# Performance work log

Hardware: AMD Instinct MI355X
Metric: run time of the kernel (lower is better)

Reference implementation:

```python
"""Hybrid parallel-branch backbone block for a flow-matching generator over latent tokens.

Inputs: x (BATCH, SEQ, D_MODEL) noisy latent tokens on a GRID_W-wide grid (row = t // GRID_W,
col = t % GRID_W); c (BATCH, D_MODEL) conditioning vector; ctx (BATCH, CTX_LEN, D_MODEL) context
tokens run as an un-noised prefix through the same layer weights; c_ctx (D_MODEL,) learned
modulation vector for context tokens. Output: (BATCH, SEQ, D_MODEL) latent stream after DEPTH
layers and a final RMSNorm.

Each layer: adaLN(SiLU(c)) -> RMSNorm+modulate -> ONE combined input projection partitioned into
four parallel branches [bidirectional Mamba-2 SSD | multi-scale pooling | short gated conv |
bidirectional multi-scale retention] -> per-branch projection to D_MODEL, per-channel sigmoid
gates from the normalised input, sum -> one output projection -> gated residual; then
RMSNorm+modulate -> gated ConvFFN -> gated residual.
"""
import math
import jax, jax.numpy as jnp
from jax import lax
import numpy as np

D_MODEL = 2048
BATCH = 4
SEQ = 4096
DEPTH = 4

GRID_W = 64
CTX_LEN = 256
EPS = 1e-6
CONV_K = 3
CHUNK = 128
N_BRANCH = 4
BRANCH_WIDTH = D_MODEL // 2
SSD_INNER = BRANCH_WIDTH
SSD_HEAD_DIM = 64
SSD_HEADS = SSD_INNER // SSD_HEAD_DIM
SSD_GROUPS = 4
SSD_STATE = 128
SSD_CONV_CH = SSD_INNER + 2 * SSD_GROUPS * SSD_STATE
POOL_WIDTH = BRANCH_WIDTH
POOL_WINDOWS = (2, 4, 8, 16)
N_POOL = len(POOL_WINDOWS)
POOL_GROUP = POOL_WIDTH // N_POOL
SC_WIDTH = BRANCH_WIDTH
RET_V = BRANCH_WIDTH
RET_HEADS = 8
RET_V_HEAD = RET_V // RET_HEADS
RET_K_HEAD = RET_V_HEAD // 2
RET_QK = RET_HEADS * RET_K_HEAD
ROPE_BASE = 10000.0
D_FF = 256 * ((8 * D_MODEL // 3 + 255) // 256)
SPLIT_SIZES = (SSD_INNER, SSD_CONV_CH, SSD_HEADS, POOL_WIDTH, SC_WIDTH, SC_WIDTH, SC_WIDTH,
               RET_QK, RET_QK, RET_V, RET_V)
IN_COLS = sum(SPLIT_SIZES)
SPLIT_OFFSETS = tuple(int(o) for o in np.cumsum(SPLIT_SIZES)[:-1])


def rmsnorm(x, w):
    xf = x.astype(jnp.float32)
    y = xf * lax.rsqrt(jnp.mean(jnp.square(xf), axis=-1, keepdims=True) + EPS)
    return (y * w).astype(x.dtype)


def head_layernorm(y):
    yf = y.astype(jnp.float32)
    mu = jnp.mean(yf, axis=-1, keepdims=True)
    var = jnp.mean(jnp.square(yf - mu), axis=-1, keepdims=True)
    return ((yf - mu) * lax.rsqrt(var + EPS)).astype(y.dtype)


def modulate(h, shift, scale):
    return h * (1.0 + scale) + shift


def dwconv_centered(u, w):
    k_taps = w.shape[0]
    pad = k_taps // 2
    n = u.shape[1]
    up = jnp.pad(u, ((0, 0), (pad, pad), (0, 0)))
    y = up[:, 0:n] * w[0]
    for j in range(1, k_taps):
        y = y + up[:, j:j + n] * w[j]
    return y


def chunked_scan(q, k, v, log_a, h0):
    '''Chunkwise linear recurrence h_t = exp(a_t) h_{t-1} + k_t^T v_t, y_t = q_t h_t.
    q, k: (B, L, H, N); v: (B, L, H, P); log_a: (B, L, H) (<= 0); h0: (B, H, N, P).
    Returns y (B, L, H, P) and final state (B, H, N, P).'''
    bsz, n, nh, dn = q.shape
    dp = v.shape[-1]
    nc = n // CHUNK
    f32 = jnp.float32
    qc = q.astype(f32).reshape(bsz, nc, CHUNK, nh, dn)
    kc = k.astype(f32).reshape(bsz, nc, CHUNK, nh, dn)
    vc = v.astype(f32).reshape(bsz, nc, CHUNK, nh, dp)
    cum = jnp.cumsum(log_a.astype(f32).reshape(bsz, nc, CHUNK, nh), axis=2)
    causal = jnp.tril(jnp.ones((CHUNK, CHUNK), dtype=bool))[None, None, :, :, None]
    seg = cum[:, :, :, None, :] - cum[:, :, None, :, :]
    decay = jnp.exp(jnp.where(causal, seg, -jnp.inf))
    scores = jnp.einsum('bcihn,bcjhn->bcijh', qc, kc) * decay
    y_intra = jnp.einsum('bcijh,bcjhp->bcihp', scores, vc)
    last = cum[:, :, -1:, :]
    w_in = jnp.exp(last - cum)
    states = jnp.einsum('bcjhn,bcjhp->bchnp', kc * w_in[..., None], vc)
    chunk_decay = jnp.exp(last[:, :, 0, :])

    def step(h, inp):
        s, d = inp
        return h * d[:, :, None, None] + s, h

    h_final, h_enter = lax.scan(step, h0.astype(f32),
                                (jnp.moveaxis(states, 1, 0), jnp.moveaxis(chunk_decay, 1, 0)))
    h_enter = jnp.moveaxis(h_enter, 0, 1)
    y_inter = jnp.einsum('bcihn,bchnp->bcihp', qc, h_enter) * jnp.exp(cum)[..., None]
    y = (y_intra + y_inter).reshape(bsz, n, nh, dp)
    return y.astype(q.dtype), h_final


def bidir_scan(q, k, v_f, v_b, la_f, la_b, h0_f, h0_b):
    y_f, h_f = chunked_scan(q, k, v_f, la_f, h0_f)
    fl = lambda a: jnp.flip(a, axis=1)
    y_b, h_b = chunked_scan(fl(q), fl(k), fl(v_b), fl(la_b), h0_b)
    return y_f + fl(y_b), h_f, h_b


def axial_rope(t, rows):
    dh = t.shape[-1]
    half = dh // 2
    quarter = half // 2
    f32 = jnp.float32
    row = jnp.repeat(jnp.arange(rows), GRID_W).astype(f32)
    col = jnp.tile(jnp.arange(GRID_W), rows).astype(f32)
    inv = ROPE_BASE ** (-jnp.arange(quarter, dtype=f32) / quarter)

    def rot(xp, pos):
        ang = pos[:, None] * inv[None, :]
        cos = jnp.cos(ang)[None, :, None, :]
        sin = jnp.sin(ang)[None, :, None, :]
        x1 = xp[..., :quarter].astype(f32)
        x2 = xp[..., quarter:].astype(f32)
        return jnp.concatenate([x1 * cos - x2 * sin, x1 * sin + x2 * cos], axis=-1)

    return jnp.concatenate([rot(t[..., :half], row), rot(t[..., half:], col)], axis=-1).astype(t.dtype)


def multiscale_pool(u, pool_w, pool_scale):
    bsz, n, _ = u.shape
    f32 = jnp.float32
    g = u.reshape(bsz, n, N_POOL, POOL_GROUP).astype(f32)
    cs = jnp.pad(jnp.cumsum(g, axis=1), ((0, 0), (1, 0), (0, 0), (0, 0)))
    t = jnp.arange(n)
    means = []
    for gi, win in enumerate(POOL_WINDOWS):
        lo = jnp.clip(t - win // 2, 0, n)
        hi = jnp.clip(t - win // 2 + win, 0, n)
        csg = cs[:, :, gi]
        s = csg[:, hi] - csg[:, lo]
        means.append(s / (hi - lo).astype(f32)[None, :, None])
    pooled = (jnp.stack(means, axis=2) - g).astype(u.dtype)
    y = jnp.einsum('blgc,gcd->blgd', pooled, pool_w)
    return y.reshape(bsz, n, POOL_WIDTH) * pool_scale


def stream_features(h, lp, rows):
    bsz, n, _ = h.shape
    f32 = jnp.float32
    u = h @ lp['w_in']
    z, xbc, dt_raw, pool_in, sc_b, sc_c, sc_x, rq, rk, rv, rg = jnp.split(u, SPLIT_OFFSETS, axis=-1)
    xbc = jax.nn.silu(dwconv_centered(xbc, lp['ssd_conv_w']) + lp['ssd_conv_b'])
    xs, bm, cm = jnp.split(xbc, (SSD_INNER, SSD_INNER + SSD_GROUPS * SSD_STATE), axis=-1)
    xh = xs.reshape(bsz, n, SSD_HEADS, SSD_HEAD_DIM)
    rep = SSD_HEADS // SSD_GROUPS
    bm = jnp.repeat(bm.reshape(bsz, n, SSD_GROUPS, SSD_STATE), rep, axis=2)
    cm = jnp.repeat(cm.reshape(bsz, n, SSD_GROUPS, SSD_STATE), rep, axis=2)
    dt = jax.nn.softplus(dt_raw.astype(f32)[:, :, None, :] + lp['ssd_dt_bias'].astype(f32))
    a = -jnp.exp(lp['ssd_a_log'].astype(f32))
    la = dt * a
    v = xh[:, :, None] * dt[..., None]
    ssd = (cm, bm, v[:, :, 0], v[:, :, 1], la[:, :, 0], la[:, :, 1])
    q = rq.reshape(bsz, n, RET_HEADS, RET_K_HEAD) * (RET_K_HEAD ** -0.5)
    k = rk.reshape(bsz, n, RET_HEADS, RET_K_HEAD)
    if rows is not None:
        q = axial_rope(q, rows)
        k = axial_rope(k, rows)
    vr = rv.reshape(bsz, n, RET_HEADS, RET_V_HEAD)
    la_r = jnp.broadcast_to(jax.nn.log_sigmoid(lp['ret_decay_logit'].astype(f32)), (bsz, n, 2, RET_HEADS))
    ret = (q, k, vr, vr, la_r[:, :, 0], la_r[:, :, 1])
    return dict(ssd=ssd, ret=ret, xh=xh, z=z, pool_in=pool_in, sc=(sc_b, sc_c, sc_x), rg=rg)


def mixer_out(h, f, y_ssd_scan, y_ret_scan, lp):
    bsz, n, _ = h.shape
    y = (y_ssd_scan + f['xh'] * lp['ssd_d'][:, None]).reshape(bsz, n, SSD_INNER)
    y_ssd = rmsnorm(y * jax.nn.silu(f['z']), lp['ssd_norm_w'])
    y_pool = multiscale_pool(f['pool_in'], lp['pool_w'], lp['pool_scale'])
    sc_b, sc_c, sc_x = f['sc']
    y_sc = sc_b * dwconv_centered(sc_c * sc_x, lp['sconv_w'])
    y_ret = jax.nn.silu(f['rg']) * head_layernorm(y_ret_scan).reshape(bsz, n, RET_V)
    merged = None
    for i, yb in enumerate((y_ssd, y_pool, y_sc, y_ret)):
        gate = jax.nn.sigmoid(h @ lp['w_gate'][i] + lp['b_gate'][i])
        term = gate * (yb @ lp['w_branch'][i])
        merged = term if merged is None else merged + term
    return merged @ lp['w_o']


def conv_ffn(h, lp):
    u = dwconv_centered(h @ lp['ffn_up'], lp['ffn_conv_w']) + lp['ffn_conv_b']
    a, b = jnp.split(u, 2, axis=-1)
    return (jax.nn.silu(a) * b) @ lp['ffn_down']


def setup_inputs(seed: int = 0) -> dict:
    key = jax.random.key(seed)
    k = jax.random.split(key, 28)
    f32 = jnp.float32
    L, D = DEPTH, D_MODEL

    def nrm(kk, shape, scale):
        return jax.random.normal(kk, shape, f32) * scale

    def gain(kk, shape):
        return 1.0 + nrm(kk, shape, 0.02)

    dt0 = jnp.exp(jax.random.uniform(k[11], (L, 2, SSD_HEADS), f32, math.log(1e-3), math.log(1e-1)))
    gam = 1.0 - jnp.exp2(-(5.0 + jnp.arange(RET_HEADS, dtype=f32)))
    gam_logit = jnp.log(gam) - jnp.log1p(-gam)
    return {
        'x': nrm(k[0], (BATCH, SEQ, D), 1.0),
        'c': nrm(k[1], (BATCH, D), 1.0),
        'ctx': nrm(k[2], (BATCH, CTX_LEN, D), 1.0),
        'c_ctx': nrm(k[3], (D,), 1.0),
        'w_mod': nrm(k[4], (L, D, 6 * D), 0.5 * D ** -0.5),
        'b_mod': nrm(k[5], (L, 6 * D), 0.01),
        'norm1_w': gain(k[6], (L, D)),
        'w_in': nrm(k[7], (L, D, IN_COLS), D ** -0.5),
        'ssd_conv_w': nrm(k[8], (L, CONV_K, SSD_CONV_CH), CONV_K ** -0.5),
        'ssd_conv_b': nrm(k[9], (L, SSD_CONV_CH), 0.01),
        'ssd_a_log': jnp.log(jax.random.uniform(k[10], (L, 2, SSD_HEADS), f32, 1.0, 16.0)),
        'ssd_dt_bias': dt0 + jnp.log(-jnp.expm1(-dt0)),
        'ssd_d': 1.0 + nrm(k[12], (L, SSD_HEADS), 0.1),
        'ssd_norm_w': gain(k[13], (L, SSD_INNER)),
        'pool_w': nrm(k[14], (L, N_POOL, POOL_GROUP, POOL_GROUP), POOL_GROUP ** -0.5),
        'pool_scale': gain(k[15], (L, POOL_WIDTH)),
        'sconv_w': nrm(k[16], (L, CONV_K, SC_WIDTH), CONV_K ** -0.5),
        'ret_decay_logit': jnp.broadcast_to(gam_logit, (L, 2, RET_HEADS)) + nrm(k[17], (L, 2, RET_HEADS), 0.05),
        'w_branch': nrm(k[18], (L, N_BRANCH, BRANCH_WIDTH, D), BRANCH_WIDTH ** -0.5),
        'w_gate': nrm(k[19], (L, N_BRANCH, D, D), D ** -0.5),
        'b_gate': nrm(k[20], (L, N_BRANCH, D), 0.01),
        'w_o': nrm(k[21], (L, D, D), D ** -0.5),
        'norm2_w': gain(k[22], (L, D)),
        'ffn_up': nrm(k[23], (L, D, 2 * D_FF), D ** -0.5),
        'ffn_conv_w': nrm(k[24], (L, CONV_K, 2 * D_FF), CONV_K ** -0.5),
        'ffn_conv_b': nrm(k[25], (L, 2 * D_FF), 0.01),
        'ffn_down': nrm(k[26], (L, D_FF, D), D_FF ** -0.5),
        'final_norm_w': gain(k[27], (D,)),
    }


def reference(x, c, ctx, c_ctx, w_mod, b_mod, norm1_w, w_in, ssd_conv_w, ssd_conv_b, ssd_a_log,
              ssd_dt_bias, ssd_d, ssd_norm_w, pool_w, pool_scale, sconv_w, ret_decay_logit,
              w_branch, w_gate, b_gate, w_o, norm2_w, ffn_up, ffn_conv_w, ffn_conv_b, ffn_down,
              final_norm_w):
    bsz, n_lat, _ = x.shape
    rows = n_lat // GRID_W
    xl, xc = x, ctx
    ssd0 = jnp.zeros((bsz, SSD_HEADS, SSD_STATE, SSD_HEAD_DIM), jnp.float32)
    ret0 = jnp.zeros((bsz, RET_HEADS, RET_K_HEAD, RET_V_HEAD), jnp.float32)
    for l in range(DEPTH):
        lp = dict(w_in=w_in[l], ssd_conv_w=ssd_conv_w[l], ssd_conv_b=ssd_conv_b[l],
                  ssd_a_log=ssd_a_log[l], ssd_dt_bias=ssd_dt_bias[l], ssd_d=ssd_d[l],
                  ssd_norm_w=ssd_norm_w[l], pool_w=pool_w[l], pool_scale=pool_scale[l],
                  sconv_w=sconv_w[l], ret_decay_logit=ret_decay_logit[l], w_branch=w_branch[l],
                  w_gate=w_gate[l], b_gate=b_gate[l], w_o=w_o[l], ffn_up=ffn_up[l],
                  ffn_conv_w=ffn_conv_w[l], ffn_conv_b=ffn_conv_b[l], ffn_down=ffn_down[l])
        sh1, sc1, g1, sh2, sc2, g2 = jnp.split((jax.nn.silu(c) @ w_mod[l] + b_mod[l])[:, None, :], 6, axis=-1)
        csh1, csc1, cg1, csh2, csc2, cg2 = jnp.split(jax.nn.silu(c_ctx) @ w_mod[l] + b_mod[l], 6, axis=-1)
        hl = modulate(rmsnorm(xl, norm1_w[l]), sh1, sc1)
        hc = modulate(rmsnorm(xc, norm1_w[l]), csh1, csc1)
        fl = stream_features(hl, lp, rows)
        fc = stream_features(hc, lp, None)
        yc_ssd, hf_ssd, hb_ssd = bidir_scan(*fc['ssd'], ssd0, ssd0)
        yc_ret, hf_ret, hb_ret = bidir_scan(*fc['ret'], ret0, ret0)
        yl_ssd, _, _ = bidir_scan(*fl['ssd'], hf_ssd, hb_ssd)
        yl_ret, _, _ = bidir_scan(*fl['ret'], hf_ret, hb_ret)
        xl = xl + g1 * mixer_out(hl, fl, yl_ssd, yl_ret, lp)
        xl = xl + g2 * conv_ffn(modulate(rmsnorm(xl, norm2_w[l]), sh2, sc2), lp)
        if l < DEPTH - 1:
            xc = xc + cg1 * mixer_out(hc, fc, yc_ssd, yc_ret, lp)
            xc = xc + cg2 * conv_ffn(modulate(rmsnorm(xc, norm2_w[l]), csh2, csc2), lp)
    return rmsnorm(xl, final_norm_w)
```

## Files before the change

### kernel.hip

```cpp
#include <hip/hip_runtime.h>
#include <cstdio>
#include <cstdint>

#ifndef MK_PER_PHASE
#define MK_PER_PHASE 0
#endif

namespace pg8 {
#define PG8_LAS __attribute__((address_space(3)))
typedef unsigned short bf16_t;
typedef short bf16x8 __attribute__((ext_vector_type(8)));
typedef float f32x4 __attribute__((ext_vector_type(4)));
typedef unsigned u32x4 __attribute__((ext_vector_type(4)));
constexpr int BM = 256, BK = 64, HALF = 128, HTB = HALF * BK * 2, STAGE_BYTES = 8 * HTB, NXCD = 8, WGM = 8;

__host__ __device__ __forceinline__ int lds_byte(int r, int c) { const int st = (r >> 4) * 2 + (c >> 5), rr = r & 15, cc = c & 31, ob = rr * 64 + cc * 2; return st * 1024 + (ob ^ (((ob >> 9) & 1) << 5)); }
__host__ __device__ __forceinline__ void stage_rc(int b, int& R, int& C) { const int st = b / 1024, sb = b % 1024, swz = sb ^ (((sb >> 9) & 1) << 5); R = (st >> 1) * 16 + swz / 64; C = (st & 1) * 32 + (swz % 64) / 2; }
__host__ __device__ __forceinline__ int perm32(int rho) { const int n = rho >> 4, i = rho & 15; return 8 * (i >> 2) + 4 * n + (i & 3); }

struct Unit { int pm, pn, sub; };
struct Gemm { const char* A; const char* B; size_t a_tile, a_pn, a_sub, b_tile, b_sub; int lda, ldb, K; size_t kstepA = (size_t)(BK * 2); };

template <int NSUB> struct TileOrder {
    int nM, nN, nwg, G, c, wgm;
    __device__ __forceinline__ void init(int nM_, int nN_, int G_, int c_, int wgm_ = 4) { nM = nM_; nN = nN_; nwg = nM * nN; G = G_; c = c_; wgm = wgm_; }
    __device__ __forceinline__ bool next(int i, Unit& u) const {
        const int sub = i % NSUB; const long L = (long)(i / NSUB) * G + c; if (L >= nwg) return false;
        int wgid = (int)L; { const int q = nwg / NXCD, r = nwg % NXCD, xcd = wgid % NXCD, off = wgid / NXCD; wgid = (xcd < r ? xcd * (q + 1) : r * (q + 1) + (xcd - r) * q) + off; }
        const int nig = wgm * nN, gid = wgid / nig, fm = gid * wgm, gsz = (nM - fm) < wgm ? (nM - fm) : wgm;
        u.pm = fm + ((wgid % nig) % gsz); u.pn = (wgid % nig) / gsz; u.sub = sub; return true;
    }
};

template <int NSUB> struct SplitOrder {
    int nM, nN, pm0, G, c;
    __device__ __forceinline__ void init(int nM_, int nN_, int pm0_, int G_, int c_) { nM = nM_; nN = nN_; pm0 = pm0_; G = G_; c = c_; }
    __device__ __forceinline__ bool next(int i, Unit& u) const {
        const int j = i * G + c; if (j >= nM * nN * NSUB) return false;
        const int tile = j / NSUB; u.sub = j % NSUB; u.pm = pm0 + tile / nN; u.pn = tile % nN; return true;
    }
};
typedef __bf16 bf16x2_t __attribute__((ext_vector_type(2)));
typedef float f32x2_t __attribute__((ext_vector_type(2)));
__device__ __forceinline__ unsigned cvt_pk_bf16(float lo, float hi) { const f32x2_t v = {lo, hi}; return __builtin_bit_cast(unsigned, __builtin_convertvector(v, bf16x2_t)); }

template <class Epi, class Sched>
__device__ __forceinline__ void gemm_phase(PG8_LAS unsigned char* lds, const Gemm g, const Sched& S, const Epi& E) {
    int tid_ = threadIdx.x; asm volatile("" : "+v"(tid_));
    const int tid = tid_, wid = __builtin_amdgcn_readfirstlane(tid >> 6), lane = tid & 63, wr = wid >> 2, wc = wid & 3, fr = lane & 15, fq = lane >> 4;
    const int K = g.K, nt = K / BK;
    unsigned voffA[2], voffB[2];
#pragma unroll
    for (int i = 0; i < 2; ++i) { int R, C; stage_rc(tid * 16 + i * 8192, R, C); const int Rb = Epi::PERM ? ((R & ~31) + perm32(R & 31)) : R;
        voffA[i] = (unsigned)(R * g.lda + C) * 2u; voffB[i] = (unsigned)(Rb * g.ldb + C) * 2u; }
    const size_t kstep = (size_t)(BK * 2), kstepA = g.kstepA;
    const size_t hstepA = (size_t)HALF * g.lda * 2, hstepB = (size_t)HALF * g.ldb * 2;
    const unsigned ldsw = (unsigned)wid * 1024u;
    const int aoff = lds_byte(wr * 64 + fr, fq * 8), boff = lds_byte(wc * 32 + fr, fq * 8);
#define PG8_SA(b, h) (((b) * 2 + (h)) * HTB)
#define PG8_SB(b, h) ((4 + (b) * 2 + (h)) * HTB)
#define PG8_STAGE(bufoff, gbase, voff) do { _Pragma("unroll") for (int _i = 0; _i < 2; ++_i) \
        __builtin_amdgcn_global_load_lds((const unsigned*)((const char*)(gbase) + (voff)[_i]), (PG8_LAS unsigned*)(lds + (bufoff) + ldsw + _i * 8192), 16, 0, 0); } while (0)
#define PG8_LDA(dst, b, h) do { _Pragma("unroll") for (int m = 0; m < 4; ++m) _Pragma("unroll") for (int k = 0; k < 2; ++k) dst[m][k] = *(const PG8_LAS bf16x8*)(lds + PG8_SA(b, h) + aoff + m * 2048 + k * 1024); } while (0)
#define PG8_LDB(dst, b, h) do { _Pragma("unroll") for (int n = 0; n < 2; ++n) _Pragma("unroll") for (int k = 0; k < 2; ++k) dst[n][k] = *(const PG8_LAS bf16x8*)(lds + PG8_SB(b, h) + boff + n * 2048 + k * 1024); } while (0)
#define PG8_MMA(ai, bj, At, Bt) do { __builtin_amdgcn_s_setprio(1); _Pragma("unroll") for (int m = 0; m < 4; ++m) _Pragma("unroll") for (int n = 0; n < 2; ++n) _Pragma("unroll") for (int k = 0; k < 2; ++k) \
        acc[ai][bj][m][n] = __builtin_amdgcn_mfma_f32_16x16x32_bf16(Bt[n][k], At[m][k], acc[ai][bj][m][n], 0, 0, 0); __builtin_amdgcn_s_setprio(0); } while (0)
#define PG8_WAIT_V(n) asm volatile("s_waitcnt vmcnt(" #n ")" ::: "memory")
#define PG8_WAIT_L(n) asm volatile("s_waitcnt lgkmcnt(" #n ")" ::: "memory")
#define PG8_BAR __builtin_amdgcn_s_barrier()
#define PG8_SCHED __builtin_amdgcn_sched_barrier(0)
    Unit cur, nxt; int ui = 0;
    if (!S.next(0, cur)) return;
    f32x4 acc[2][2][4][2];
#pragma unroll
    for (int a = 0; a < 2; ++a)
#pragma unroll
        for (int b = 0; b < 2; ++b)
#pragma unroll
            for (int m = 0; m < 4; ++m)
#pragma unroll
                for (int n = 0; n < 2; ++n) acc[a][b][m][n] = (f32x4){0.f, 0.f, 0.f, 0.f};
    bf16x8 At[4][2], B0[2][2], B1[2][2];
    const char* cA = g.A + (size_t)cur.pm * g.a_tile + (size_t)cur.pn * g.a_pn + (size_t)cur.sub * g.a_sub;
    const char* cB = g.B + (size_t)cur.pn * g.b_tile + (size_t)cur.sub * g.b_sub;
    PG8_STAGE(PG8_SB(0, 0), cB, voffB); PG8_STAGE(PG8_SB(0, 1), cB + hstepB, voffB); PG8_STAGE(PG8_SA(0, 0), cA, voffA); PG8_STAGE(PG8_SA(0, 1), cA + hstepA, voffA);
    if (wr == 1) PG8_BAR;
    PG8_WAIT_V(2); PG8_BAR;
    PG8_STAGE(PG8_SB(1, 0), cB + kstep, voffB); PG8_STAGE(PG8_SA(1, 0), cA + kstepA, voffA); PG8_STAGE(PG8_SB(1, 1), cB + hstepB + kstep, voffB);
    PG8_WAIT_V(6); PG8_BAR;
    for (;;) {
        const bool has_next = S.next(ui + 1, nxt);
        const char* nA = has_next ? g.A + (size_t)nxt.pm * g.a_tile + (size_t)nxt.pn * g.a_pn + (size_t)nxt.sub * g.a_sub : cA;
        const char* nB = has_next ? g.B + (size_t)nxt.pn * g.b_tile + (size_t)nxt.sub * g.b_sub : cB;
        for (int t = 0; t < nt; t += 2) {
            const bool last = (t == nt - 2);
            const char* a1 = cA + (size_t)(t + 1) * kstepA;
            const char* a2 = last ? nA : cA + (size_t)(t + 2) * kstepA; const char* b2 = last ? nB : cB + (size_t)(t + 2) * kstep;
            const char* a3 = a2 + kstepA; const char* b3 = b2 + kstep;
            PG8_LDB(B0, 0, 0); PG8_LDB(B1, 0, 1); PG8_SCHED; PG8_LDA(At, 0, 0); PG8_STAGE(PG8_SA(1, 1), a1 + hstepA, voffA);
            PG8_WAIT_V(8); PG8_WAIT_L(0); PG8_BAR; PG8_MMA(0, 0, At, B0); PG8_MMA(0, 1, At, B1); PG8_BAR; PG8_SCHED;
            PG8_LDA(At, 0, 1); PG8_STAGE(PG8_SB(0, 0), b2, voffB); PG8_STAGE(PG8_SB(0, 1), b2 + hstepB, voffB); PG8_STAGE(PG8_SA(0, 0), a2, voffA);
            PG8_WAIT_V(8); PG8_WAIT_L(0); PG8_BAR; PG8_MMA(1, 0, At, B0); PG8_MMA(1, 1, At, B1); PG8_BAR; PG8_SCHED;
            PG8_LDB(B0, 1, 0); PG8_LDB(B1, 1, 1); PG8_SCHED; PG8_LDA(At, 1, 0); PG8_STAGE(PG8_SA(0, 1), a2 + hstepA, voffA);
            PG8_WAIT_V(8); PG8_WAIT_L(0); PG8_BAR; PG8_MMA(0, 0, At, B0); PG8_MMA(0, 1, At, B1); PG8_BAR; PG8_SCHED;
            PG8_LDA(At, 1, 1); PG8_STAGE(PG8_SB(1, 0), b3, voffB); PG8_STAGE(PG8_SB(1, 1), b3 + hstepB, voffB); PG8_STAGE(PG8_SA(1, 0), a3, voffA);
            PG8_WAIT_V(8); PG8_WAIT_L(0); PG8_BAR; PG8_MMA(1, 0, At, B0); PG8_MMA(1, 1, At, B1); PG8_BAR; PG8_SCHED;
        }
        if (wr == 0) PG8_BAR;
        bool zero_acc = true;
        int fr2 = fr, fq2 = fq; asm volatile("" : "+v"(fr2), "+v"(fq2));
        if constexpr (Epi::CHAIN) zero_acc = E(acc, cur, wr, wc, fr2, fq2); else E(acc, cur, wr, wc, fr2, fq2);
        if (!has_next) break;
        if (zero_acc) {
#pragma unroll
        for (int a = 0; a < 2; ++a)
#pragma unroll
            for (int b = 0; b < 2; ++b)
#pragma unroll
                for (int m = 0; m < 4; ++m)
#pragma unroll
                    for (int n = 0; n < 2; ++n) acc[a][b][m][n] = (f32x4){0.f, 0.f, 0.f, 0.f};
        }
        cur = nxt; cA = nA; cB = nB; ++ui;
        if (wr == 1) PG8_BAR;
    }
    PG8_WAIT_V(0);
    PG8_BAR;
#undef PG8_SA
#undef PG8_SB
#undef PG8_STAGE
#undef PG8_LDA
#undef PG8_LDB
#undef PG8_MMA
#undef PG8_WAIT_V
#undef PG8_WAIT_L
#undef PG8_BAR
#undef PG8_SCHED
}
}

constexpr int NWAVES = 8;
constexpr int D = 2048, NB = 4, SEQ = 4096, CTX = 256, DEPTH = 4;
constexpr int ML = NB * SEQ;
constexpr int MC = NB * CTX;
constexpr int M = ML + MC;
constexpr int UC = 10240;
constexpr int NIG = 10496 + 8192;
constexpr int DFF = 5632, UPC = 2 * DFF;
constexpr int IN_COLS = 10256;
constexpr float EPS = 1e-6f;
constexpr int U_Z = 0, U_XBC = 1024, U_POOL = 3072, U_SCB = 4096, U_SCC = 5120, U_SCX = 6144, U_RQ = 7168, U_RK = 7680, U_RV = 8192, U_RG = 9216;

constexpr size_t MiB = 1u << 20;
constexpr size_t WS_CTL = 0, CTL_ZERO_BYTES = 128 * 1024;
constexpr size_t WS_MOD = 1 * MiB;
constexpr size_t WS_ROPE = WS_MOD + (size_t)DEPTH * 5 * 12288 * 4;
constexpr size_t WS_X = 2 * MiB;
constexpr size_t WS_H = WS_X + 136 * MiB;
constexpr size_t WS_WIG = WS_H + 68 * MiB;
constexpr size_t WS_WB = WS_WIG + 73 * MiB;
constexpr size_t WS_WO = WS_WB + 16 * MiB;
constexpr size_t WS_WUP = WS_WO + 8 * MiB;
constexpr size_t WS_WDN = WS_WUP + 44 * MiB;
constexpr size_t WS_WPOOL = WS_WDN + 22 * MiB;
constexpr size_t W_SPAN = WS_WPOOL + 1 * MiB - WS_WIG;
constexpr size_t WS_U = WS_WIG + 2 * W_SPAN;
constexpr size_t WS_DT = WS_U + 340 * MiB;
constexpr size_t WS_G = WS_DT + 2 * MiB;
constexpr size_t WS_UP = WS_U;
constexpr size_t WS_CUMA = WS_G + 140 * MiB;
constexpr size_t WS_DTA = WS_CUMA + 4 * MiB;
constexpr size_t WS_PART = WS_G + 152 * MiB;
constexpr size_t WS_XBCA = WS_G + 272 * MiB;
constexpr size_t WS_RQK = WS_XBCA + 68 * MiB;
constexpr size_t WS_YS = WS_RQK + 34 * MiB;
constexpr size_t WS_YB = WS_YS + 136 * MiB;
constexpr size_t WS_POOLED = WS_YB + 136 * MiB;
constexpr size_t WS_MERGED = WS_POOLED + 34 * MiB;
constexpr size_t WS_MRG32 = WS_XBCA;
constexpr size_t WS_ACT = WS_XBCA;
constexpr size_t WS_END = WS_MERGED + 68 * MiB;
static_assert(WS_UP + (size_t)M * UPC * 2 <= WS_XBCA, "UP overlay");
static_assert(WS_DTA + 4 * MiB <= WS_PART && WS_PART + 32 * MiB <= WS_XBCA, "PART");
static_assert(WS_UP + (size_t)M * UPC * 2 <= WS_CUMA && WS_DTA + 4 * MiB <= WS_XBCA && (size_t)2 * 16 * M * 4 <= 4 * MiB, "cum/dt arrays");
static_assert(WS_ACT + (size_t)M * DFF * 2 <= WS_YB, "ACT overlay");
static_assert(WS_MRG32 + (size_t)M * D * 4 <= WS_YS + 34 * MiB, "MRG32 overlay");
static_assert(WS_ROPE + 8192 <= WS_X, "mod/rope");
__host__ __device__ __forceinline__ size_t yb_off(int row, int col) { return (size_t)(row >> 8) * (256 * 1024) + (size_t)(col >> 6) * (256 * 64) + (size_t)((row & 255) * 64 + (col & 63)); }
constexpr size_t YS_STRIDE = (size_t)M * 1024;

constexpr int CW_TMO = 0, CW_CODE = 1, CW_BAR = 4096, CW_Q = 16384, CW_FIN = 20480;

constexpr int RING_OFF = 0, RING_BYTES = 131072;
constexpr int LDSCTL_OFF = RING_BYTES, MISC_OFF = LDSCTL_OFF + 320;
constexpr int LDS_BYTES = 147456;

#define GAS __attribute__((address_space(1)))
#define LAS __attribute__((address_space(3)))
typedef unsigned short bf16;
typedef unsigned v4u __attribute__((ext_vector_type(4)));
typedef unsigned v2u __attribute__((ext_vector_type(2)));
typedef float f32x4 __attribute__((ext_vector_type(4)));
typedef float f32x16 __attribute__((ext_vector_type(16)));
typedef short bf16x8 __attribute__((ext_vector_type(8)));
typedef GAS unsigned gu32;
#define RLX_AGENT __ATOMIC_RELAXED, __HIP_MEMORY_SCOPE_AGENT
#define LDS_WAIT() asm volatile("s_waitcnt lgkmcnt(0)" ::: "memory")
#define VM_WAIT() asm volatile("s_waitcnt vmcnt(0)" ::: "memory")
__device__ __forceinline__ unsigned f2bf(float f) { return (unsigned)__builtin_bit_cast(unsigned short, (__bf16)f); }
__device__ __forceinline__ unsigned pk2(float lo, float hi) { return pg8::cvt_pk_bf16(lo, hi); }
__device__ __forceinline__ float bflo(unsigned w) { return __builtin_bit_cast(float, w << 16); }
__device__ __forceinline__ float bfhi(unsigned w) { return __builtin_bit_cast(float, w & 0xffff0000u); }
__device__ __forceinline__ float bf1(unsigned short b) { return __builtin_bit_cast(float, (unsigned)b << 16); }
__device__ __forceinline__ void unpack8(const v4u w, float (&f)[8]) { f[0] = bflo(w.x); f[1] = bfhi(w.x); f[2] = bflo(w.y); f[3] = bfhi(w.y); f[4] = bflo(w.z); f[5] = bfhi(w.z); f[6] = bflo(w.w); f[7] = bfhi(w.w); }
__device__ __forceinline__ v4u pack8(const float (&f)[8]) { v4u w; w.x = pk2(f[0], f[1]); w.y = pk2(f[2], f[3]); w.z = pk2(f[4], f[5]); w.w = pk2(f[6], f[7]); return w; }
__device__ __forceinline__ float sigmoidf_(float x) { return __builtin_amdgcn_rcpf(1.0f + __expf(-x)); }
__device__ __forceinline__ float siluf_(float x) { return x * sigmoidf_(x); }
__device__ __forceinline__ float softplusf_(float x) { return fmaxf(x, 0.f) + log1pf(expf(-fabsf(x))); }
template <int CTRL> __device__ __forceinline__ float dppf(float v) { return __builtin_bit_cast(float, __builtin_amdgcn_update_dpp(0, __builtin_bit_cast(int, v), CTRL, 0xf, 0xf, true)); }
__device__ __forceinline__ float red8(float v) { v += dppf<0xB1>(v); v += dppf<0x4E>(v); v += dppf<0x141>(v); return v; }
__device__ __forceinline__ float wave_sum(float v) {
    v = red8(v); v += dppf<0x140>(v);
    v += __builtin_bit_cast(float, __builtin_amdgcn_ds_swizzle(__builtin_bit_cast(int, v), 0x401F));
    return __builtin_bit_cast(float, __builtin_amdgcn_readlane(__builtin_bit_cast(int, v), 0)) + __builtin_bit_cast(float, __builtin_amdgcn_readlane(__builtin_bit_cast(int, v), 32));
}

#define XB_TMO      128
#define XB_XCNT(j)  (256  + 64 * (j))
#define XB_XSUB(j)  (1280 + 64 * (j))
#define XB_XGEN(j)  (2304 + 64 * (j))
#define XB_TOP      3328
#define XB_TOPGEN   3392
#define XCD_BAR_WORDS 3456
#define XB_SPIN_CAP (1u << 18)
__device__ __forceinline__ unsigned xb_ld(unsigned* p)              { return __hip_atomic_load(p, __ATOMIC_RELAXED, __HIP_MEMORY_SCOPE_AGENT); }
__device__ __forceinline__ unsigned xb_add(unsigned* p, unsigned v) { return __hip_atomic_fetch_add(p, v, __ATOMIC_RELAXED, __HIP_MEMORY_SCOPE_AGENT); }
__device__ __forceinline__ unsigned xb_xcc_id() { return (unsigned)__builtin_amdgcn_s_getreg((3 << 11) | 20) & 0xFu; }
#define XB_SPIN(cond, bar) do { unsigned _sp = 0; while (cond) { __builtin_amdgcn_s_sleep(1); \
    if ((++_sp & 255u) == 0u) { if (xb_ld(&(bar)[XB_TMO])) break; if (_sp > XB_SPIN_CAP) { atomicAdd(&(bar)[XB_TMO], 1u); break; } } } } while (0)
struct XcdBarrier { unsigned* bar; unsigned x; volatile LAS unsigned* st; };
__device__ __forceinline__ XcdBarrier xcd_barrier_post(unsigned* bar, volatile LAS unsigned* st) {
    XcdBarrier b; b.bar = bar; b.x = xb_xcc_id(); b.st = st;
    if (threadIdx.x == 0) (void)xb_add(&bar[XB_XCNT(b.x)], 1u);
    return b;
}
__device__ __forceinline__ void xcd_barrier_complete(unsigned* bar, unsigned x, unsigned& nloc, unsigned& nx) {
    const unsigned G = gridDim.x * gridDim.y * gridDim.z;
    unsigned sum, cnt, mine, sp = 0u;
    for (;;) {
        sum = 0u; cnt = 0u; mine = 0u;
#pragma unroll
        for (unsigned j = 0; j < 16; ++j) { const unsigned c = xb_ld(&bar[XB_XCNT(j)]); sum += c; cnt += (c > 0u) ? 1u : 0u; mine = (j == x) ? c : mine; }
        if (sum == G) break;
        __builtin_amdgcn_s_sleep(1);
        if ((++sp & 255u) == 0u) { if (xb_ld(&bar[XB_TMO])) break; if (sp > XB_SPIN_CAP) { atomicAdd(&bar[XB_TMO], 1u); break; } }
    }
    nloc = mine > 0u ? mine : 1u; nx = cnt > 0u ? cnt : 1u;
}
__device__ __forceinline__ void xcd_barrier(const XcdBarrier& b) {
    asm volatile("s_waitcnt vmcnt(0)" ::: "memory");
    __syncthreads();
    if (threadIdx.x == 0) {
        unsigned* bar = b.bar;
        __builtin_amdgcn_s_waitcnt(0);
        unsigned nloc = b.st[0], nx = b.st[1];
        if (nloc == 0u) { xcd_barrier_complete(bar, b.x, nloc, nx); b.st[0] = nloc; b.st[1] = nx; }
        const unsigned old = xb_add(&bar[XB_XSUB(b.x)], 1u);
        const unsigned gen = old / nloc;
        if (old + 1u == (gen + 1u) * nloc) {
            __builtin_amdgcn_fence(__ATOMIC_RELEASE, "agent");
            asm volatile("s_waitcnt vmcnt(0)" ::: "memory");
            const unsigned og = xb_add(&bar[XB_TOP], 1u);
            const unsigned tg = og / nx;
            if (og + 1u == (tg + 1u) * nx) xb_add(&bar[XB_TOPGEN], 1u);
            else XB_SPIN(xb_ld(&bar[XB_TOPGEN]) == tg, bar);
            __builtin_amdgcn_fence(__ATOMIC_ACQUIRE, "agent");
            xb_add(&bar[XB_XGEN(b.x)], 1u);
            asm volatile("s_waitcnt vmcnt(0)" ::: "memory");
        } else {
            XB_SPIN(xb_ld(&bar[XB_XGEN(b.x)]) == gen, bar);
            __builtin_amdgcn_fence(__ATOMIC_ACQUIRE, "agent");
            asm volatile("s_waitcnt vmcnt(0)" ::: "memory");
        }
    }
    __syncthreads();
}

struct Args {
    const float* in[28];
    float* out; unsigned char* ws;
    int ph_lo, ph_hi, variant, pad;
};
struct Frame {
    LAS unsigned char* lds;
    int tid, lane, wave, G, bid, variant;
    unsigned char* ws;
    const float* const* in;
};
__device__ __forceinline__ void frame_refresh(Frame& F) {
    int t = threadIdx.x; asm volatile("" : "+v"(t)); F.tid = t; F.lane = t & 63; F.wave = __builtin_amdgcn_readfirstlane(t >> 6);
    int b = blockIdx.x; asm volatile("" : "+s"(b)); F.bid = b;
}
enum { I_X = 0, I_C, I_CTX, I_CCTX, I_WMOD, I_BMOD, I_NORM1, I_WIN, I_SSDCW, I_SSDCB, I_SSDALOG, I_SSDDTB, I_SSDD, I_SSDNW, I_POOLW, I_POOLS, I_SCONVW, I_RETDL,
       I_WBR, I_WGATE, I_BGATE, I_WO, I_NORM2, I_FFNUP, I_FFNCW, I_FFNCB, I_FFNDN, I_FNW };

__device__ __forceinline__ void seq_bounds(int row, int& s0, int& s1) {
    if (row < ML) { s0 = row & ~(SEQ - 1); s1 = s0 + SEQ; } else { s0 = ML + ((row - ML) & ~(CTX - 1)); s1 = s0 + CTX; }
}
__device__ __forceinline__ int mod_vec(int row) { return row < ML ? (row >> 12) : 4; }

__device__ __forceinline__ void phase_mod(Frame& F) {
    frame_refresh(F);
    LAS float* sv = (LAS float*)(F.lds);
    LAS float* red = (LAS float*)(F.lds + 5 * 2048 * 4);
    const float* c = F.in[I_C]; const float* cc = F.in[I_CCTX];
    for (int i = F.tid; i < 5 * 2048; i += 512) { const int v = i >> 11, k = i & 2047; const float x = v < 4 ? c[v * 2048 + k] : cc[k]; sv[i] = siluf_(x); }
    __syncthreads();
    float* MOD = (float*)(F.ws + WS_MOD);
    for (int it = F.bid; it < DEPTH * 48; it += F.G) {
        const int l = it / 48, jb = it % 48;
        const float* W = F.in[I_WMOD] + (size_t)l * 2048 * 12288 + jb * 256 + 4 * F.lane;
        float a[5][4];
#pragma unroll
        for (int v = 0; v < 5; ++v) { a[v][0] = a[v][1] = a[v][2] = a[v][3] = 0.f; }
        const int k0 = F.wave * 256;
#pragma unroll 4
        for (int k = 0; k < 256; ++k) {
            const f32x4 w = *(const f32x4*)(W + (size_t)(k0 + k) * 12288);
#pragma unroll
            for (int v = 0; v < 5; ++v) { const float s = sv[v * 2048 + k0 + k]; a[v][0] += s * w.x; a[v][1] += s * w.y; a[v][2] += s * w.z; a[v][3] += s * w.w; }
        }
#pragma unroll
        for (int v = 0; v < 5; ++v) *(LAS f32x4*)(red + (F.wave * 5 + v) * 256 + 4 * F.lane) = (f32x4){a[v][0], a[v][1], a[v][2], a[v][3]};
        __syncthreads();
        for (int i = F.tid; i < 5 * 256; i += 512) { const int v = i >> 8, j = i & 255; float s = 0.f;
#pragma unroll
            for (int w = 0; w < 8; ++w) s += red[(w * 5 + v) * 256 + j];
            MOD[((size_t)l * 5 + v) * 12288 + jb * 256 + j] = s + F.in[I_BMOD][l * 12288 + jb * 256 + j]; }
        __syncthreads();
    }
    if (F.bid == F.G - 1) {
        float* R = (float*)(F.ws + WS_ROPE);
        for (int i = F.tid; i < 1024; i += 512) { const int pos = i >> 4, m = i & 15; const float inv = powf(10000.0f, -(float)m / 16.0f); const float ang = (float)pos * inv; R[2 * i] = cosf(ang); R[2 * i + 1] = sinf(ang); }
    }
}

template <class RowMap>
__device__ __forceinline__ void transpose_item(const float* W, int K, int N, bf16* WT, const RowMap& rm, LAS float* scr, int item, int lane) {
    const int nblk = (N + 31) / 32, kb = item / nblk, nb = item % nblk, k0 = 64 * kb, n0 = 32 * nb;
    const int ncl = min(n0 + (lane & 31), N - 1);
    const float* src = W + (size_t)(k0 + (lane >> 5)) * N + ncl;
    float t[32];
#pragma unroll
    for (int i = 0; i < 32; ++i) t[i] = src[(size_t)(2 * i) * N];
    __builtin_amdgcn_sched_barrier(0);
#pragma unroll
    for (int i = 0; i < 32; ++i) scr[(2 * i + (lane >> 5)) * 33 + (lane & 31)] = t[i];
    LDS_WAIT(); asm volatile("" ::: "memory");
    const int c = lane & 7;
#pragma unroll
    for (int j = 0; j < 4; ++j) { const int n = (lane >> 3) + 8 * j; const LAS float* s = scr + (8 * c) * 33 + n;
        v4u o; o.x = pk2(s[0 * 33], s[1 * 33]); o.y = pk2(s[2 * 33], s[3 * 33]); o.z = pk2(s[4 * 33], s[5 * 33]); o.w = pk2(s[6 * 33], s[7 * 33]);
        if (n0 + n < N) *(GAS v4u*)(WT + (size_t)rm(n0 + n) * K + k0 + 8 * c) = o; }
    LDS_WAIT(); asm volatile("" ::: "memory");
}
struct RowId { int off; __device__ __forceinline__ int operator()(int n) const { return n + off; } };
struct RowUp { __device__ __forceinline__ int operator()(int n) const { const int h = n >= DFF ? 1 : 0, c = n - h * DFF; return (c >> 7) * 256 + h * 128 + (c & 127); } };
struct RowWin { __device__ __forceinline__ int operator()(int n) const { return n < 3072 ? n : (n < 3088 ? 10240 + (n - 3072) : n - 16); } };

constexpr int CI_IN = 32 * 321, CI_G1 = 32 * 64, CI_B1 = 16 * 64, CI_O = 32 * 64, CI_UP = 32 * 352, CI_DN = 88 * 64, CI_P1 = 4 * 8, CI_Z = 30;
constexpr int NITW = CI_IN + 4 * CI_G1 + 4 * CI_B1 + CI_O + CI_UP + CI_DN + 4 * CI_P1 + CI_Z;
__device__ __forceinline__ void convert_item(Frame& F, int l, int it, LAS float* scr, int lane) {
    unsigned char* wb = F.ws + (size_t)(l & 1) * W_SPAN;
    bf16* WIG = (bf16*)(wb + WS_WIG); bf16* WB = (bf16*)(wb + WS_WB); bf16* WO = (bf16*)(wb + WS_WO);
    bf16* WUP = (bf16*)(wb + WS_WUP); bf16* WDN = (bf16*)(wb + WS_WDN); bf16* WPOOL = (bf16*)(wb + WS_WPOOL);
    int r = it;
    if (r < CI_IN) { transpose_item(F.in[I_WIN] + (size_t)l * 2048 * IN_COLS, 2048, IN_COLS, WIG, RowWin{}, scr, r, lane); return; } r -= CI_IN;
    if (r < 4 * CI_G1) { const int i = r / CI_G1; transpose_item(F.in[I_WGATE] + ((size_t)l * 4 + i) * 2048 * 2048, 2048, 2048, WIG, RowId{10496 + i * 2048}, scr, r % CI_G1, lane); return; } r -= 4 * CI_G1;
    if (r < 4 * CI_B1) { const int i = r / CI_B1; transpose_item(F.in[I_WBR] + ((size_t)l * 4 + i) * 1024 * 2048, 1024, 2048, WB + (size_t)i * 2048 * 1024, RowId{0}, scr, r % CI_B1, lane); return; } r -= 4 * CI_B1;
    if (r < CI_O) { transpose_item(F.in[I_WO] + (size_t)l * 2048 * 2048, 2048, 2048, WO, RowId{0}, scr, r, lane); return; } r -= CI_O;
    if (r < CI_UP) { transpose_item(F.in[I_FFNUP] + (size_t)l * 2048 * UPC, 2048, UPC, WUP, RowUp{}, scr, r, lane); return; } r -= CI_UP;
    if (r < CI_DN) { transpose_item(F.in[I_FFNDN] + (size_t)l * DFF * 2048, DFF, 2048, WDN, RowId{0}, scr, r, lane); return; } r -= CI_DN;
    if (r < 4 * CI_P1) { const int g = r / CI_P1; transpose_item(F.in[I_POOLW] + ((size_t)l * 4 + g) * 256 * 256, 256, 256, WPOOL + (size_t)g * 256 * 256, RowId{0}, scr, r % CI_P1, lane); return; } r -= 4 * CI_P1;
    {
        unsigned char* base = (unsigned char*)WIG + (size_t)(10256 + 8 * r) * 2048 * 2;
#pragma unroll 4
        for (int k = 0; k < 32; ++k) *(GAS v4u*)(base + (size_t)(k * 64 + lane) * 16) = (v4u){0u, 0u, 0u, 0u};
    }
}
__device__ __forceinline__ void steal_convert(Frame& F, int l, int finidx, bool drain) {
    frame_refresh(F);
    gu32* q = (gu32*)(F.ws + WS_CTL) + CW_Q + 64 * l;
    gu32* fin = (gu32*)(F.ws + WS_CTL) + CW_FIN + 64 * finidx;
    volatile LAS unsigned* box = (volatile LAS unsigned*)(F.lds + MISC_OFF);
    LAS float* scr = (LAS float*)(F.lds + F.wave * 16384);
    unsigned finv = 0;
    if (F.tid == 0 && !drain) finv = __hip_atomic_fetch_add(fin, 1u, RLX_AGENT) + 1u;
    for (;;) {
        if (F.tid == 0) { unsigned v = 0xffffffffu;
            if (drain || finv < (unsigned)F.G) { v = __hip_atomic_fetch_add(q, 1u, RLX_AGENT); if (!drain) finv = __hip_atomic_load(fin, RLX_AGENT); }
            box[0] = v; }
        __syncthreads();
        const unsigned got = box[0];
        __syncthreads();
        if (got == 0xffffffffu) break;
        const int base = (int)got * 8;
        if (base >= NITW) break;
        { const int wi = base + F.wave; if (wi < NITW) convert_item(F, l, wi, scr, F.lane); }
    }
}

template <bool FIRST>
__device__ __forceinline__ void phase_norm(Frame& F, int l, const float* nw, int sh_off, int sc_off, int nrows, bool addpart = false) {
    frame_refresh(F);
    float* X = (float*)(F.ws + WS_X); bf16* H = (bf16*)(F.ws + WS_H); const float* MOD = (const float*)(F.ws + WS_MOD);
    const int gw = F.bid * NWAVES + F.wave, NGW = F.G * NWAVES;
    for (int row = gw; row < nrows; row += NGW) {
        const float* src = FIRST ? (row < ML ? F.in[I_X] + (size_t)row * D : F.in[I_CTX] + (size_t)(row - ML) * D) : X + (size_t)row * D;
        f32x4 v[8]; float ss = 0.f;
#pragma unroll
        for (int j = 0; j < 8; ++j) { v[j] = *(const f32x4*)(src + 256 * j + 4 * F.lane); ss += (v[j].x * v[j].x + v[j].y * v[j].y) + (v[j].z * v[j].z + v[j].w * v[j].w); }
        if (FIRST) {
#pragma unroll
            for (int j = 0; j < 8; ++j) *(f32x4*)(X + (size_t)row * D + 256 * j + 4 * F.lane) = v[j];
        }
        if (!FIRST && addpart && row >= ML) {
            const float* P = (const float*)(F.ws + WS_PART) + (size_t)(row - ML) * D;
            ss = 0.f;
#pragma unroll
            for (int j = 0; j < 8; ++j) {
#pragma unroll
                for (int sp = 0; sp < 4; ++sp) v[j] += *(const f32x4*)(P + (size_t)sp * MC * D + 256 * j + 4 * F.lane);
                *(f32x4*)(X + (size_t)row * D + 256 * j + 4 * F.lane) = v[j];
                ss += (v[j].x * v[j].x + v[j].y * v[j].y) + (v[j].z * v[j].z + v[j].w * v[j].w);
            }
        }
        const float rs = rsqrtf(wave_sum(ss) * (1.0f / D) + EPS);
        const float* mv = MOD + ((size_t)l * 5 + mod_vec(row)) * 12288;
#pragma unroll
        for (int j = 0; j < 8; ++j) { const int c = 256 * j + 4 * F.lane;
            const f32x4 w = *(const f32x4*)(nw + c), sh = *(const f32x4*)(mv + sh_off + c), sc = *(const f32x4*)(mv + sc_off + c);
            const f32x4 y = v[j] * rs * w; const f32x4 h = y * (sc + 1.0f) + sh;
            v2u o; o.x = pk2(h.x, h.y); o.y = pk2(h.z, h.w); *(v2u*)(H + (size_t)row * D + c) = o; }
    }
}
__device__ __forceinline__ void phase_final(Frame& F, float* out) {
    frame_refresh(F);
    const float* X = (const float*)(F.ws + WS_X); const float* nw = F.in[I_FNW];
    const int gw = F.bid * NWAVES + F.wave, NGW = F.G * NWAVES;
    for (int row = gw; row < ML; row += NGW) {
        f32x4 v[8]; float ss = 0.f;
#pragma unroll
        for (int j = 0; j < 8; ++j) { v[j] = *(const f32x4*)(X + (size_t)row * D + 256 * j + 4 * F.lane); ss += (v[j].x * v[j].x + v[j].y * v[j].y) + (v[j].z * v[j].z + v[j].w * v[j].w); }
        const float rs = rsqrtf(wave_sum(ss) * (1.0f / D) + EPS);
#pragma unroll
        for (int j = 0; j < 8; ++j) { const int c = 256 * j + 4 * F.lane; *(f32x4*)(out + (size_t)row * D + c) = v[j] * rs * *(const f32x4*)(nw + c); }
    }
}

__device__ __forceinline__ v4u ldrow(const bf16* base, int row, int ld, int col, bool ok) { return ok ? *(const v4u*)(base + (size_t)row * ld + col) : (v4u){0u, 0u, 0u, 0u}; }
__device__ __forceinline__ void ld8f(const float* p, float (&f)[8]) { const f32x4 a = *(const f32x4*)p, b = *(const f32x4*)(p + 4); f[0] = a.x; f[1] = a.y; f[2] = a.z; f[3] = a.w; f[4] = b.x; f[5] = b.y; f[6] = b.z; f[7] = b.w; }

__device__ __forceinline__ void sc_task(Frame& F, int l, int r, int lane) {
    const bf16* U = (const bf16*)(F.ws + WS_U); bf16* YB2 = (bf16*)(F.ws + WS_YB) + 2 * YS_STRIDE;
            const int rb = r >> 1, cb = r & 1, c = cb * 512 + lane * 8, r0 = rb * 32; int s0, s1; seq_bounds(r0, s0, s1);
            float w0[8], w1[8], w2[8];
            ld8f(F.in[I_SCONVW] + ((size_t)l * 3 + 0) * 1024 + c, w0); ld8f(F.in[I_SCONVW] + ((size_t)l * 3 + 1) * 1024 + c, w1); ld8f(F.in[I_SCONVW] + ((size_t)l * 3 + 2) * 1024 + c, w2);
            for (int r4 = r0; r4 < r0 + 32; r4 += 4) {
                v4u bc[6], bx[6], bg[4];
#pragma unroll
                for (int k = 0; k < 6; ++k) { const int s = r4 - 1 + k; const bool ok = s >= s0 && s < s1; bc[k] = ldrow(U, s, UC, U_SCC + c, ok); bx[k] = ldrow(U, s, UC, U_SCX + c, ok); }
#pragma unroll
                for (int k = 0; k < 4; ++k) bg[k] = ldrow(U, r4 + k, UC, U_SCB + c, true);
                float pr[6][8];
#pragma unroll
                for (int k = 0; k < 6; ++k) { float a[8], b[8]; unpack8(bc[k], a); unpack8(bx[k], b);
#pragma unroll
                    for (int e = 0; e < 8; ++e) pr[k][e] = a[e] * b[e]; }
#pragma unroll
                for (int j = 0; j < 4; ++j) { float g[8], o[8]; unpack8(bg[j], g);
#pragma unroll
                    for (int e = 0; e < 8; ++e) o[e] = g[e] * (w0[e] * pr[j][e] + w1[e] * pr[j + 1][e] + w2[e] * pr[j + 2][e]);
                    *(v4u*)(YB2 + yb_off(r4 + j, c)) = pack8(o); }
            }
}
__device__ __forceinline__ void sc_phase(Frame& F, int l, int c, int Gs) {
    frame_refresh(F);
    const int gw = c * NWAVES + F.wave, NGW = Gs * NWAVES;
    for (int task = gw; task < (M / 32) * 2; task += NGW) sc_task(F, l, task, F.lane);
}
template <int HMAX>
__device__ __forceinline__ void pool_task(const bf16* U, bf16* POOLED, int r0, int s0, int s1, int c, int half) {
    constexpr int NR = 8 + 2 * HMAX - 1, HA = HMAX / 2;
    const bool big = (half == HMAX);
    for (int r8 = r0; r8 < r0 + 32; r8 += 8) {
        v4u buf[NR];
#pragma unroll
        for (int k = 0; k < NR; ++k) { const int s = r8 - HMAX + k; buf[k] = ldrow(U, s, UC, U_POOL + c, s >= s0 && s < s1); }
        float sa[8], sb[8];
#pragma unroll
        for (int e = 0; e < 8; ++e) { sa[e] = 0.f; sb[e] = 0.f; }
#pragma unroll
        for (int k = 0; k < 2 * HMAX; ++k) { float t[8]; unpack8(buf[k], t);
#pragma unroll
            for (int e = 0; e < 8; ++e) { sb[e] += t[e]; if (k >= HA && k < HMAX + HA) sa[e] += t[e]; } }
#pragma unroll
        for (int j = 0; j < 8; ++j) {
            const int rr = r8 + j; int lo = rr - half, hi = rr + half; lo = lo < s0 ? s0 : lo; hi = hi > s1 ? s1 : hi;
            float x[8], o[8]; unpack8(buf[j + HMAX], x); const float inv = 1.0f / (float)(hi - lo);
#pragma unroll
            for (int e = 0; e < 8; ++e) o[e] = (big ? sb[e] : sa[e]) * inv - x[e];
            *(v4u*)(POOLED + (size_t)rr * 1024 + c) = pack8(o);
            if (j < 7) {
                float tin[8], tout[8];
                unpack8(buf[j + 2 * HMAX], tin); unpack8(buf[j], tout);
#pragma unroll
                for (int e = 0; e < 8; ++e) sb[e] += tin[e] - tout[e];
                unpack8(buf[j + HMAX + HA], tin); unpack8(buf[j + HA], tout);
#pragma unroll
                for (int e = 0; e < 8; ++e) sa[e] += tin[e] - tout[e];
            }
        }
    }
}
__device__ __forceinline__ void phase_pre(Frame& F, int l) {
    frame_refresh(F);
    const bf16* U = (const bf16*)(F.ws + WS_U);
    bf16* XBCA = (bf16*)(F.ws + WS_XBCA); bf16* RQK = (bf16*)(F.ws + WS_RQK); bf16* YB2 = (bf16*)(F.ws + WS_YB) + 2 * YS_STRIDE; bf16* POOLED = (bf16*)(F.ws + WS_POOLED);
    const float* ROPE = (const float*)(F.ws + WS_ROPE);
    const int gw = F.bid * NWAVES + F.wave, NGW = F.G * NWAVES, lane = F.lane;
    constexpr int NRB = M / 32;
    constexpr int T_CUM = (M / 64) * 2, T_XBC = NRB * 4, T_POOL = NRB * 2, T_ROPE = NRB;
    float* CUMA = (float*)(F.ws + WS_CUMA); float* DTA = (float*)(F.ws + WS_DTA); const float* DT = (const float*)(F.ws + WS_DT);
    for (int task = gw; task < T_CUM + T_XBC + T_POOL + T_ROPE; task += NGW) {
        int r = task;
        if (r < T_CUM) {
            const int blk = r >> 1, dir = r & 1, row = blk * 64 + (dir ? 63 - lane : lane);
            for (int hh = 0; hh < 16; ++hh) {
                const float dt = softplusf_(DT[(size_t)row * 16 + hh] + F.in[I_SSDDTB][(l * 2 + dir) * 16 + hh]);
                float cum = dt * -expf(F.in[I_SSDALOG][(l * 2 + dir) * 16 + hh]);
#pragma unroll
                for (int o = 1; o < 64; o <<= 1) { const float t = __shfl_up(cum, o); if (lane >= o) cum += t; }
                CUMA[(size_t)(dir * 16 + hh) * M + row] = cum; DTA[(size_t)(dir * 16 + hh) * M + row] = dt;
            }
            continue;
        }
        r -= T_CUM;
        if (r < T_XBC) {
            const int rb = r >> 2, cb = r & 3, c = cb * 512 + lane * 8, r0 = rb * 32; int s0, s1; seq_bounds(r0, s0, s1);
            float w0[8], w1[8], w2[8], bb[8];
            ld8f(F.in[I_SSDCW] + ((size_t)l * 3 + 0) * 2048 + c, w0); ld8f(F.in[I_SSDCW] + ((size_t)l * 3 + 1) * 2048 + c, w1); ld8f(F.in[I_SSDCW] + ((size_t)l * 3 + 2) * 2048 + c, w2); ld8f(F.in[I_SSDCB] + (size_t)l * 2048 + c, bb);
            v4u bufA[10], bufB[10];
#define XBC_LOAD(buf, r8_) do { _Pragma("unroll") for (int k = 0; k < 10; ++k) { const int s = (r8_) - 1 + k; buf[k] = ldrow(U, s, UC, U_XBC + c, s >= s0 && s < s1); } } while (0)
#define XBC_COMP(buf, r8_) do { _Pragma("unroll") for (int j = 0; j < 8; ++j) { \
                    float p[8], q[8], n[8], o[8]; unpack8(buf[j], p); unpack8(buf[j + 1], q); unpack8(buf[j + 2], n); \
                    _Pragma("unroll") for (int e = 0; e < 8; ++e) o[e] = siluf_(w0[e] * p[e] + w1[e] * q[e] + w2[e] * n[e] + bb[e]); \
                    *(v4u*)(XBCA + (size_t)((r8_) + j) * 2048 + c) = pack8(o); } } while (0)
            XBC_LOAD(bufA, r0);
            XBC_LOAD(bufB, r0 + 8);  XBC_COMP(bufA, r0);
            XBC_LOAD(bufA, r0 + 16); XBC_COMP(bufB, r0 + 8);
            XBC_LOAD(bufB, r0 + 24); XBC_COMP(bufA, r0 + 16);
            XBC_COMP(bufB, r0 + 24);
#undef XBC_LOAD
#undef XBC_COMP
            continue;
        }
        r -= T_XBC;
        if (r < T_POOL) {
            const int rb = r >> 1, cb = r & 1, c = cb * 512 + lane * 8, r0 = rb * 32; int s0, s1; seq_bounds(r0, s0, s1);
            const int grp = c >> 8, half = 1 << grp;
            if (cb == 0) pool_task<2>(U, POOLED, r0, s0, s1, c, half); else pool_task<8>(U, POOLED, r0, s0, s1, c, half);
            continue;
        }
        r -= T_POOL;
        {
            const int r0 = r * 32; int s0, s1; seq_bounds(r0, s0, s1);
            const int qk = lane >> 5, rem = lane & 31, head = rem >> 2, part = (rem >> 1) & 1, sub = rem & 1;
            const int c1 = head * 64 + part * 32 + sub * 8, c2 = c1 + 16; const float scl = qk == 0 ? 0.125f : 1.0f;
            const int ucol = (qk == 0 ? U_RQ : U_RK);
            for (int r8 = r0; r8 < r0 + 32; r8 += 8) {
                v4u b1[8], b2[8];
#pragma unroll
                for (int k = 0; k < 8; ++k) { b1[k] = ldrow(U, r8 + k, UC, ucol + c1, true); b2[k] = ldrow(U, r8 + k, UC, ucol + c2, true); }
#pragma unroll
                for (int k = 0; k < 8; ++k) {
                    const int rr = r8 + k; float x1[8], x2[8], o1[8], o2[8]; unpack8(b1[k], x1); unpack8(b2[k], x2);
                    if (rr < ML) {
                        const int t = rr - s0, pos = part == 0 ? (t >> 6) : (t & 63);
                        const float* rp = ROPE + (size_t)(pos * 16 + sub * 8) * 2;
#pragma unroll
                        for (int e = 0; e < 8; ++e) { const float cs = rp[2 * e], sn = rp[2 * e + 1]; o1[e] = (x1[e] * cs - x2[e] * sn) * scl; o2[e] = (x1[e] * sn + x2[e] * cs) * scl; }
                    } else {
#pragma unroll
                        for (int e = 0; e < 8; ++e) { o1[e] = x1[e] * scl; o2[e] = x2[e] * scl; }
                    }
                    *(v4u*)(RQK + (size_t)rr * 1024 + qk * 512 + c1) = pack8(o1); *(v4u*)(RQK + (size_t)rr * 1024 + qk * 512 + c2) = pack8(o2);
                }
            }
        }
    }
}

#define MFMA32(a, b, c) __builtin_amdgcn_mfma_f32_32x32x16_bf16((a), (b), (c), 0, 0, 0)
#define SCAN_BAR() do { asm volatile("s_waitcnt lgkmcnt(0)" ::: "memory"); __builtin_amdgcn_s_barrier(); asm volatile("" ::: "memory"); } while (0)
typedef short s16x4 __attribute__((ext_vector_type(4)));
__device__ __forceinline__ bf16x8 tr_frag(LAS unsigned char* tile, int rs, int c, int ks, int lane) {
    const int h = lane >> 5, blk = (lane >> 4) & 1, q = (lane & 15) >> 2, p = lane & 3;
    LAS unsigned char* a0 = tile + (16 * ks + 8 * h + q) * rs + (32 * c + 16 * blk + 4 * p) * 2;
    const s16x4 lo = __builtin_amdgcn_ds_read_tr16_b64_v4i16((LAS s16x4*)a0);
    const s16x4 hi = __builtin_amdgcn_ds_read_tr16_b64_v4i16((LAS s16x4*)(a0 + 4 * rs));
    return __builtin_shufflevector(lo, hi, 0, 1, 2, 3, 4, 5, 6, 7);
}
template <int DN, int DP, bool SSD>
__device__ __forceinline__ void scan_unit(Frame& F, int l, int b, int h, int dir) {
    frame_refresh(F);
    constexpr int RSQ = (DN + 8) * 2, RSK2 = DN * 2 + 64, RSV = DP * 2 + 64, RSJ = 72 * 2;
    constexpr int O_Q = 0, O_K = O_Q + 64 * RSQ, O_K2 = O_K + 64 * RSQ, O_V = O_K2 + 64 * RSK2, O_VW = O_V + 64 * RSV, O_S = O_VW + 64 * RSV, O_HST = O_S + 64 * RSJ, O_CUM = O_HST + DP * RSQ, O_END = O_CUM + 256;
    static_assert(O_END <= RING_BYTES, "scan LDS");
    LAS unsigned char* lds = F.lds;
    const int tid = F.tid, lane = F.lane, w = F.wave, r = lane & 31, hh = lane >> 5;
    const bf16* XBCA = (const bf16*)(F.ws + WS_XBCA); const bf16* RQK = (const bf16*)(F.ws + WS_RQK); const bf16* U = (const bf16*)(F.ws + WS_U);
    const float* CUMA = (const float*)(F.ws + WS_CUMA) + (size_t)(dir * 16 + h) * M; const float* DTA = (const float*)(F.ws + WS_DTA) + (size_t)(dir * 16 + h) * M;
    bf16* YS = (bf16*)(F.ws + WS_YS) + (size_t)((SSD ? 0 : 2) + dir) * YS_STRIDE;
    const int ycol = SSD ? h * 64 : h * 128;
    float la_const = 0.f;
    if (!SSD) la_const = -softplusf_(-F.in[I_RETDL][(l * 2 + dir) * 8 + h]);
    for (int i = tid; i < DP * RSQ / 16; i += 512) *(LAS v4u*)(lds + O_HST + i * 16) = (v4u){0u, 0u, 0u, 0u};
    f32x16 Hs;
#pragma unroll
    for (int i = 0; i < 16; ++i) Hs[i] = 0.f;
    const int tok8 = tid >> 3, ch8 = tid & 7, tok16 = tid >> 4, ch16 = tid & 15;
    constexpr int NPF = 2;
    v4u preb[NPF][5]; float pcum[NPF], pdt[NPF], pcl[NPF], pcw[NPF];
#pragma unroll
    for (int u = 0; u < NPF; ++u) { pcum[u] = 0.f; pdt[u] = 1.f; pcl[u] = 0.f; pcw[u] = 0.f;
#pragma unroll
        for (int k = 0; k < 5; ++k) preb[u][k] = (v4u){0u, 0u, 0u, 0u}; }
    auto row_of = [&](int st, int i) -> int {
        int base, sub;
        if (st < 4) { base = ML + b * CTX; sub = dir ? 3 - st : st; } else { base = b * SEQ; sub = dir ? 67 - st : st - 4; }
        return base + sub * 64 + (dir ? 63 - i : i);
    };
#define SCAN_PREFETCH(st_, pre, u_) do { \
        const int rn_ = row_of((st_), tok8), rw0_ = row_of((st_), tok16), rw1_ = row_of((st_), 32 + tok16); \
        if (SSD) { const int g = h >> 2; \
            pre[0] = *(const v4u*)(XBCA + (size_t)rn_ * 2048 + h * 64 + 8 * ch8); \
            pre[1] = *(const v4u*)(XBCA + (size_t)rw0_ * 2048 + 1024 + g * 128 + 8 * ch16); pre[2] = *(const v4u*)(XBCA + (size_t)rw1_ * 2048 + 1024 + g * 128 + 8 * ch16); \
            pre[3] = *(const v4u*)(XBCA + (size_t)rw0_ * 2048 + 1536 + g * 128 + 8 * ch16); pre[4] = *(const v4u*)(XBCA + (size_t)rw1_ * 2048 + 1536 + g * 128 + 8 * ch16); \
            pcum[u_] = CUMA[rn_]; pdt[u_] = DTA[rn_]; pcl[u_] = CUMA[row_of((st_), 63)]; pcw[u_] = CUMA[row_of((st_), lane)]; \
        } else { \
            pre[0] = *(const v4u*)(RQK + (size_t)rn_ * 1024 + h * 64 + 8 * ch8); pre[1] = *(const v4u*)(RQK + (size_t)rn_ * 1024 + 512 + h * 64 + 8 * ch8); \
            pre[2] = *(const v4u*)(U + (size_t)rw0_ * UC + U_RV + h * 128 + 8 * ch16); pre[3] = *(const v4u*)(U + (size_t)rw1_ * UC + U_RV + h * 128 + 8 * ch16); \
        } } while (0)
#pragma unroll
    for (int u = 0; u < NPF; ++u) SCAN_PREFETCH(u, preb[u], u);
    for (int st2 = 0; st2 < 68; st2 += NPF) {
#pragma unroll
    for (int u = 0; u < NPF; ++u) {
        const int st = st2 + u;
        v4u (&pre)[5] = preb[u];
        float clast;
        if (SSD) {
            clast = pcl[u];
            const float dtx = pdt[u], wx = __expf(clast - pcum[u]);
            float x[8], v[8], vw[8]; unpack8(pre[0], x);
#pragma unroll
            for (int e = 0; e < 8; ++e) { v[e] = x[e] * dtx; vw[e] = v[e] * wx; }
            *(LAS v4u*)(lds + O_V + tok8 * RSV + 16 * ch8) = pack8(v); *(LAS v4u*)(lds + O_VW + tok8 * RSV + 16 * ch8) = pack8(vw);
            *(LAS v4u*)(lds + O_K + tok16 * RSQ + 16 * ch16) = pre[1]; *(LAS v4u*)(lds + O_K + (32 + tok16) * RSQ + 16 * ch16) = pre[2];
            *(LAS v4u*)(lds + O_K2 + tok16 * RSK2 + 16 * ch16) = pre[1]; *(LAS v4u*)(lds + O_K2 + (32 + tok16) * RSK2 + 16 * ch16) = pre[2];
            *(LAS v4u*)(lds + O_Q + tok16 * RSQ + 16 * ch16) = pre[3]; *(LAS v4u*)(lds + O_Q + (32 + tok16) * RSQ + 16 * ch16) = pre[4];
            if (w == 0) *(LAS float*)(lds + O_CUM + 4 * lane) = pcw[u];
        } else {
            clast = la_const * 64.f;
            *(LAS v4u*)(lds + O_Q + tok8 * RSQ + 16 * ch8) = pre[0];
            *(LAS v4u*)(lds + O_K + tok8 * RSQ + 16 * ch8) = pre[1]; *(LAS v4u*)(lds + O_K2 + tok8 * RSK2 + 16 * ch8) = pre[1];
            const float w0 = __expf(la_const * (float)(63 - tok16)), w1 = __expf(la_const * (float)(31 - tok16));
            float v0[8], v1[8], q0[8], q1[8]; unpack8(pre[2], v0); unpack8(pre[3], v1);
#pragma unroll
            for (int e = 0; e < 8; ++e) { q0[e] = v0[e] * w0; q1[e] = v1[e] * w1; }
            *(LAS v4u*)(lds + O_V + tok16 * RSV + 16 * ch16) = pre[2]; *(LAS v4u*)(lds + O_V + (32 + tok16) * RSV + 16 * ch16) = pre[3];
            *(LAS v4u*)(lds + O_VW + tok16 * RSV + 16 * ch16) = pack8(q0); *(LAS v4u*)(lds + O_VW + (32 + tok16) * RSV + 16 * ch16) = pack8(q1);
            if (w == 0) *(LAS float*)(lds + O_CUM + 4 * lane) = la_const * (float)(lane + 1);
        }
        SCAN_BAR();
        if (st + NPF < 68) SCAN_PREFETCH(st + NPF, pre, u);
        const float dcy = __expf(clast);
        if (w < 4) {
            const int jb = w >> 1, ib = w & 1;
            f32x16 acc;
#pragma unroll
            for (int i = 0; i < 16; ++i) acc[i] = 0.f;
            if (!(jb == 1 && ib == 0)) {
                bf16x8 fa[DN / 16], fq[DN / 16];
#pragma unroll
                for (int kk = 0; kk < DN / 16; ++kk) {
                    fa[kk] = *(const LAS bf16x8*)(lds + O_K + (jb * 32 + r) * RSQ + (kk * 16 + 8 * hh) * 2);
                    fq[kk] = *(const LAS bf16x8*)(lds + O_Q + (ib * 32 + r) * RSQ + (kk * 16 + 8 * hh) * 2);
                }
                __builtin_amdgcn_sched_barrier(0);
#pragma unroll
                for (int kk = 0; kk < DN / 16; ++kk) acc = MFMA32(fa[kk], fq[kk], acc);
            }
            const int i = ib * 32 + r; const float ci = *(const LAS float*)(lds + O_CUM + 4 * i);
#pragma unroll
            for (int g4 = 0; g4 < 4; ++g4) {
                const int j0 = jb * 32 + 8 * g4 + 4 * hh; const f32x4 cj = *(const LAS f32x4*)(lds + O_CUM + 4 * j0);
                float v[4];
#pragma unroll
                for (int e = 0; e < 4; ++e) { const float cje = e == 0 ? cj.x : (e == 1 ? cj.y : (e == 2 ? cj.z : cj.w)); v[e] = (j0 + e <= i) ? acc[4 * g4 + e] * __expf(ci - cje) : 0.f; }
                v2u o; o.x = pk2(v[0], v[1]); o.y = pk2(v[2], v[3]);
                *(LAS v2u*)(lds + O_S + i * RSJ + j0 * 2) = o;
            }
        }
        SCAN_BAR();
        for (int blk = w; blk < (DP / 32) * 2; blk += 8) {
            const int pb = blk >> 1, ib = blk & 1;
            f32x16 a1, a2;
#pragma unroll
            for (int i = 0; i < 16; ++i) { a1[i] = 0.f; a2[i] = 0.f; }
            bf16x8 fv[4], fs[4], fh[DN / 16], fq[DN / 16];
#pragma unroll
            for (int kk = 0; kk < 4; ++kk) {
                fv[kk] = tr_frag(lds + O_V, RSV, pb, kk, lane);
                fs[kk] = *(const LAS bf16x8*)(lds + O_S + (ib * 32 + r) * RSJ + (kk * 16 + 8 * hh) * 2);
            }
#pragma unroll
            for (int kk = 0; kk < DN / 16; ++kk) {
                fh[kk] = *(const LAS bf16x8*)(lds + O_HST + (pb * 32 + r) * RSQ + (kk * 16 + 8 * hh) * 2);
                fq[kk] = *(const LAS bf16x8*)(lds + O_Q + (ib * 32 + r) * RSQ + (kk * 16 + 8 * hh) * 2);
            }
            __builtin_amdgcn_sched_barrier(0);
#pragma unroll
            for (int kk = 0; kk < 4; ++kk) a1 = MFMA32(fv[kk], fs[kk], a1);
#pragma unroll
            for (int kk = 0; kk < DN / 16; ++kk) a2 = MFMA32(fh[kk], fq[kk], a2);
            const int i = ib * 32 + r; const float ei = __expf(*(const LAS float*)(lds + O_CUM + 4 * i));
            const int row = row_of(st, i);
#pragma unroll
            for (int g4 = 0; g4 < 4; ++g4) {
                const int p0 = pb * 32 + 8 * g4 + 4 * hh;
                v2u o; o.x = pk2(a1[4 * g4 + 0] + ei * a2[4 * g4 + 0], a1[4 * g4 + 1] + ei * a2[4 * g4 + 1]); o.y = pk2(a1[4 * g4 + 2] + ei * a2[4 * g4 + 2], a1[4 * g4 + 3] + ei * a2[4 * g4 + 3]);
                *(v2u*)(YS + (size_t)row * 1024 + ycol + p0) = o;
            }
        }
        {
            const int nb = w / (DP / 32), pb = w % (DP / 32);
#pragma unroll
            for (int i = 0; i < 16; ++i) Hs[i] *= dcy;
            bf16x8 fk[4], fw[4];
#pragma unroll
            for (int kk = 0; kk < 4; ++kk) {
                fk[kk] = tr_frag(lds + O_K2, RSK2, nb, kk, lane);
                fw[kk] = tr_frag(lds + O_VW, RSV, pb, kk, lane);
            }
            __builtin_amdgcn_sched_barrier(0);
#pragma unroll
            for (int kk = 0; kk < 4; ++kk) Hs = MFMA32(fk[kk], fw[kk], Hs);
            SCAN_BAR();
#pragma unroll
            for (int g4 = 0; g4 < 4; ++g4) {
                const int n0 = nb * 32 + 8 * g4 + 4 * hh;
                v2u o; o.x = pk2(Hs[4 * g4 + 0], Hs[4 * g4 + 1]); o.y = pk2(Hs[4 * g4 + 2], Hs[4 * g4 + 3]);
                *(LAS v2u*)(lds + O_HST + (pb * 32 + r) * RSQ + n0 * 2) = o;
            }
        }
    }
    }
    __syncthreads();
#undef SCAN_PREFETCH
}

__device__ __forceinline__ void phase_fin(Frame& F, int l, int nrows) {
    frame_refresh(F);
    const bf16* U = (const bf16*)(F.ws + WS_U); const bf16* YS = (const bf16*)(F.ws + WS_YS); bf16* YB = (bf16*)(F.ws + WS_YB);
    const float* nw = F.in[I_SSDNW] + (size_t)l * 1024; const float* dskp = F.in[I_SSDD] + (size_t)l * 16; const bf16* XBCA = (const bf16*)(F.ws + WS_XBCA);
    const int gw = F.bid * NWAVES + F.wave, NGW = F.G * NWAVES, lane = F.lane;
    for (int row = gw; row < nrows; row += NGW) {
        {
            float g[2][8]; float ss = 0.f;
#pragma unroll
            for (int k = 0; k < 2; ++k) { const int c = k * 512 + 8 * lane; float yf[8], yb[8], z[8];
                unpack8(*(const v4u*)(YS + (size_t)row * 1024 + c), yf); unpack8(*(const v4u*)(YS + YS_STRIDE + (size_t)row * 1024 + c), yb); unpack8(*(const v4u*)(U + (size_t)row * UC + U_Z + c), z);
                float xs[8]; unpack8(*(const v4u*)(XBCA + (size_t)row * 2048 + c), xs); const float dsk = dskp[c >> 6];
#pragma unroll
                for (int e = 0; e < 8; ++e) { g[k][e] = (yf[e] + yb[e] + dsk * xs[e]) * siluf_(z[e]); ss += g[k][e] * g[k][e]; } }
            const float rs = rsqrtf(wave_sum(ss) * (1.0f / 1024.0f) + EPS);
#pragma unroll
            for (int k = 0; k < 2; ++k) { const int c = k * 512 + 8 * lane; float wv[8], o[8]; ld8f(nw + c, wv);
#pragma unroll
                for (int e = 0; e < 8; ++e) o[e] = g[k][e] * rs * wv[e];
                *(v4u*)(YB + yb_off(row, c)) = pack8(o); }
        }
        {
            const int c = 16 * lane; float v[16];
            { float a[8], b2[8]; unpack8(*(const v4u*)(YS + 2 * YS_STRIDE + (size_t)row * 1024 + c), a); unpack8(*(const v4u*)(YS + 3 * YS_STRIDE + (size_t)row * 1024 + c), b2);
#pragma unroll
              for (int e = 0; e < 8; ++e) v[e] = a[e] + b2[e];
              unpack8(*(const v4u*)(YS + 2 * YS_STRIDE + (size_t)row * 1024 + c + 8), a); unpack8(*(const v4u*)(YS + 3 * YS_STRIDE + (size_t)row * 1024 + c + 8), b2);
#pragma unroll
              for (int e = 0; e < 8; ++e) v[8 + e] = a[e] + b2[e]; }
            float s = 0.f;
#pragma unroll
            for (int e = 0; e < 16; ++e) s += v[e];
            s = red8(s);
            const float mu = s * (1.0f / 128.0f); float q = 0.f;
#pragma unroll
            for (int e = 0; e < 16; ++e) { v[e] -= mu; q += v[e] * v[e]; }
            q = red8(q);
            const float rs = rsqrtf(q * (1.0f / 128.0f) + EPS);
            float g0[8], g1[8], o0[8], o1[8]; unpack8(*(const v4u*)(U + (size_t)row * UC + U_RG + c), g0); unpack8(*(const v4u*)(U + (size_t)row * UC + U_RG + c + 8), g1);
#pragma unroll
            for (int e = 0; e < 8; ++e) { o0[e] = siluf_(g0[e]) * v[e] * rs; o1[e] = siluf_(g1[e]) * v[8 + e] * rs; }
            *(v4u*)(YB + 3 * YS_STRIDE + yb_off(row, c)) = pack8(o0); *(v4u*)(YB + 3 * YS_STRIDE + yb_off(row, c + 8)) = pack8(o1);
        }
    }
}

__device__ __forceinline__ size_t act_off(int row, int col) { return (size_t)(row >> 8) * (256 * DFF) + (size_t)(col >> 6) * (256 * 64) + (size_t)((row & 255) * 64 + (col & 63)); }
__device__ __forceinline__ v4u ldedge(const bf16* EDGE, int blk, int j, int h, int c, bool ok) { return ok ? *(const v4u*)(EDGE + ((size_t)(blk * 4 + j) * 2 + h) * DFF + c) : (v4u){0u, 0u, 0u, 0u}; }
__device__ __forceinline__ void phase_ffnfix(Frame& F, int l, int nrows) {
    frame_refresh(F);
    const bf16* EDGE = (const bf16*)(F.ws + WS_UP); bf16* ACT = (bf16*)(F.ws + WS_ACT);
    const int gw = F.bid * NWAVES + F.wave, NGW = F.G * NWAVES, lane = F.lane;
    const int ntask = (nrows / 64) * 11;
    for (int task = gw; task < ntask; task += NGW) {
        const int blk = task / 11, cb = task % 11, c = cb * 512 + lane * 8, r0 = blk * 64; int s0, s1; seq_bounds(r0, s0, s1);
        const bool hp = r0 > s0, hn = r0 + 64 < s1;
        float wa0[8], wa1[8], wa2[8], ba[8], wb0[8], wb1[8], wb2[8], bb[8];
        const float* cw = F.in[I_FFNCW] + (size_t)l * 3 * UPC; const float* cbp = F.in[I_FFNCB] + (size_t)l * UPC;
        v4u ra[6], rb[6];
        ra[0] = ldedge(EDGE, blk - 1, 3, 0, c, hp); ra[1] = ldedge(EDGE, blk, 0, 0, c, true); ra[2] = ldedge(EDGE, blk, 1, 0, c, true);
        ra[3] = ldedge(EDGE, blk, 2, 0, c, true); ra[4] = ldedge(EDGE, blk, 3, 0, c, true); ra[5] = ldedge(EDGE, blk + 1, 0, 0, c, hn);
        rb[0] = ldedge(EDGE, blk - 1, 3, 1, c, hp); rb[1] = ldedge(EDGE, blk, 0, 1, c, true); rb[2] = ldedge(EDGE, blk, 1, 1, c, true);
        rb[3] = ldedge(EDGE, blk, 2, 1, c, true); rb[4] = ldedge(EDGE, blk, 3, 1, c, true); rb[5] = ldedge(EDGE, blk + 1, 0, 1, c, hn);
        ld8f(cw + c, wa0); ld8f(cw + UPC + c, wa1); ld8f(cw + 2 * UPC + c, wa2); ld8f(cbp + c, ba);
        ld8f(cw + DFF + c, wb0); ld8f(cw + UPC + DFF + c, wb1); ld8f(cw + 2 * UPC + DFF + c, wb2); ld8f(cbp + DFF + c, bb);
#pragma unroll
        for (int j = 0; j < 2; ++j) {
            float p[8], q[8], n[8], o[8], a[8];
            unpack8(ra[3 * j], p); unpack8(ra[3 * j + 1], q); unpack8(ra[3 * j + 2], n);
#pragma unroll
            for (int e = 0; e < 8; ++e) a[e] = siluf_(wa0[e] * p[e] + wa1[e] * q[e] + wa2[e] * n[e] + ba[e]);
            unpack8(rb[3 * j], p); unpack8(rb[3 * j + 1], q); unpack8(rb[3 * j + 2], n);
#pragma unroll
            for (int e = 0; e < 8; ++e) o[e] = a[e] * (wb0[e] * p[e] + wb1[e] * q[e] + wb2[e] * n[e] + bb[e]);
            *(v4u*)(ACT + act_off(r0 + 63 * j, c)) = pack8(o);
        }
    }
}

using pg8::f32x4; using pg8::Unit; using pg8::HALF; using pg8::BM;
__device__ __forceinline__ size_t gate_off(int pm, int gt, int wave, int frag, int lane) { return ((((size_t)pm * 32 + gt) * 8 + wave) * 16 + frag) * 512 + (size_t)lane * 8; }
struct EpiInGate {
    static constexpr bool PERM = true, CHAIN = false;
    bf16* U; float* DT; unsigned char* G; const float* bg; int pn0;
    __device__ __forceinline__ void operator()(const f32x4 (&acc)[2][2][4][2], const Unit& u, int wr, int wc, int fr, int fq) const {
        const int row0 = u.pm * BM + wr * 64 + fr, pn = u.pn + pn0;
        if (pn < 40) {
            const int col0 = pn * BM + wc * 32 + 8 * fq;
#pragma unroll
            for (int ai = 0; ai < 2; ++ai)
#pragma unroll
                for (int m = 0; m < 4; ++m) { bf16* rowp = U + (size_t)(row0 + ai * HALF + m * 16) * UC + col0;
#pragma unroll
                    for (int bj = 0; bj < 2; ++bj) { const f32x4 v0 = acc[ai][bj][m][0], v1 = acc[ai][bj][m][1];
                        v4u w; w.x = pg8::cvt_pk_bf16(v0[0], v0[1]); w.y = pg8::cvt_pk_bf16(v0[2], v0[3]); w.z = pg8::cvt_pk_bf16(v1[0], v1[1]); w.w = pg8::cvt_pk_bf16(v1[2], v1[3]);
                        *(v4u*)(rowp + bj * HALF) = w; } }
        } else if (pn == 40) {
            if (wc == 0 && fq < 2) {
#pragma unroll
                for (int ai = 0; ai < 2; ++ai)
#pragma unroll
                    for (int m = 0; m < 4; ++m) { float* rp = DT + (size_t)(row0 + ai * HALF + m * 16) * 16 + 8 * fq; *(f32x4*)rp = acc[ai][0][m][0]; *(f32x4*)(rp + 4) = acc[ai][0][m][1]; }
            }
        } else {
            const int col0 = (pn - 41) * BM + wc * 32 + 8 * fq;
            f32x4 bv[2][2];
#pragma unroll
            for (int bj = 0; bj < 2; ++bj)
#pragma unroll
                for (int n = 0; n < 2; ++n) bv[bj][n] = *(const f32x4*)(bg + col0 + bj * HALF + 4 * n) * -1.44269504f;
            constexpr float QC = 1.0f / 255.99f;
#pragma unroll
            for (int ai = 0; ai < 2; ++ai)
#pragma unroll
                for (int m = 0; m < 4; ++m) { unsigned char* rowp = G + gate_off(u.pm, pn - 41, wr * 4 + wc, ai * 8 + m * 2, fq * 16 + fr);
#pragma unroll
                    for (int bj = 0; bj < 2; ++bj) {
                        unsigned q[8];
#pragma unroll
                        for (int e = 0; e < 4; ++e) {
                            const float e0 = __builtin_amdgcn_exp2f(__builtin_fmaf(acc[ai][bj][m][0][e], -1.44269504f, bv[bj][0][e])), e1 = __builtin_amdgcn_exp2f(__builtin_fmaf(acc[ai][bj][m][1][e], -1.44269504f, bv[bj][1][e]));
                            q[e] = (unsigned)__builtin_amdgcn_rcpf(__builtin_fmaf(e0, QC, QC)); q[4 + e] = (unsigned)__builtin_amdgcn_rcpf(__builtin_fmaf(e1, QC, QC)); }
                        v2u w; w.x = q[0] | (q[1] << 8) | (q[2] << 16) | (q[3] << 24); w.y = q[4] | (q[5] << 8) | (q[6] << 16) | (q[7] << 24);
                        *(v2u*)(rowp + bj * 512) = w; } }
        }
    }
};
template <bool SCALE> struct EpiBf16 {
    static constexpr bool PERM = true, CHAIN = false;
    bf16* O; int ldc; const float* scale;
    __device__ __forceinline__ int operator()(const f32x4 (&acc)[2][2][4][2], const Unit& u, int wr, int wc, int fr, int fq) const {
        const int row0 = u.pm * BM + wr * 64 + fr, col0 = u.pn * BM + wc * 32 + 8 * fq;
        f32x4 sv[2][2];
        if (SCALE) {
#pragma unroll
            for (int bj = 0; bj < 2; ++bj)
#pragma unroll
                for (int n = 0; n < 2; ++n) sv[bj][n] = *(const f32x4*)(scale + col0 + bj * HALF + 4 * n);
        }
#pragma unroll
        for (int ai = 0; ai < 2; ++ai)
#pragma unroll
            for (int m = 0; m < 4; ++m) {
#pragma unroll
                for (int bj = 0; bj < 2; ++bj) { f32x4 v0 = acc[ai][bj][m][0], v1 = acc[ai][bj][m][1];
                    if (SCALE) { v0 = v0 * sv[bj][0]; v1 = v1 * sv[bj][1]; }
                    v4u w; w.x = pg8::cvt_pk_bf16(v0[0], v0[1]); w.y = pg8::cvt_pk_bf16(v0[2], v0[3]); w.z = pg8::cvt_pk_bf16(v1[0], v1[1]); w.w = pg8::cvt_pk_bf16(v1[2], v1[3]);
                    *(v4u*)(O + yb_off(row0 + ai * HALF + m * 16, col0 + bj * HALF)) = w; } }
        return 16;
    }
};
struct EpiFfn {
    static constexpr bool PERM = true, CHAIN = false;
    bf16* ACT; bf16* EDGE; const float* cw; const float* cb;
    template <int CTRL> static __device__ __forceinline__ float dpp(float x) { return __builtin_bit_cast(float, __builtin_amdgcn_update_dpp(0, __builtin_bit_cast(int, x), CTRL, 0xf, 0xf, true)); }
    template <int M> static __device__ __forceinline__ f32x4 conv4(const f32x4 (&x)[4][2], int n, const f32x4 (&w)[4], const f32x4 we0, const f32x4 we2) {
        f32x4 r;
#pragma unroll
        for (int e = 0; e < 4; ++e) { const float c = x[M][n][e];
            float t = __builtin_fmaf(w[1][e], c, w[3][e]);
            t = __builtin_fmaf(w[0][e], dpp<0x111>(c), t);
            t = __builtin_fmaf(w[2][e], dpp<0x101>(c), t);
            if (M > 0) t = __builtin_fmaf(we0[e], dpp<0x121>(x[M > 0 ? M - 1 : 0][n][e]), t);
            if (M < 3) t = __builtin_fmaf(we2[e], dpp<0x12f>(x[M < 3 ? M + 1 : 3][n][e]), t);
            r[e] = t; }
        return r;
    }
    template <int M> __device__ __forceinline__ v2u act4(const f32x4 (&xa)[4][2], const f32x4 (&xb)[4][2], int n, const f32x4 (&wa)[4], const f32x4 (&wb)[4], const f32x4 wae0, const f32x4 wae2, const f32x4 wbe0, const f32x4 wbe2) const {
        const f32x4 va = conv4<M>(xa, n, wa, wae0, wae2), vb = conv4<M>(xb, n, wb, wbe0, wbe2);
        float o[4];
#pragma unroll
        for (int e = 0; e < 4; ++e) o[e] = va[e] * __builtin_amdgcn_rcpf(1.0f + __builtin_amdgcn_exp2f(va[e] * -1.44269504f)) * vb[e];
        v2u r; r.x = pk2(o[0], o[1]); r.y = pk2(o[2], o[3]); return r;
    }
    __device__ __forceinline__ void operator()(const f32x4 (&acc)[2][2][4][2], const Unit& u, int wr, int wc, int fr, int fq) const {
        const int row0 = u.pm * BM + wr * 64 + fr, c0 = u.pn * 128 + wc * 32 + 8 * fq;
        const float e0 = fr == 0 ? 1.f : 0.f, e15 = fr == 15 ? 1.f : 0.f;
#pragma unroll
        for (int ai = 0; ai < 2; ++ai) {
            const int blk = u.pm * 4 + ai * 2 + wr;
            if (fr < 2 || fr >= 14) {
                const int j = fr < 2 ? fr : fr - 12;
                const f32x4 a0 = fr < 2 ? acc[ai][0][0][0] : acc[ai][0][3][0], a1 = fr < 2 ? acc[ai][0][0][1] : acc[ai][0][3][1];
                const f32x4 b0 = fr < 2 ? acc[ai][1][0][0] : acc[ai][1][3][0], b1 = fr < 2 ? acc[ai][1][0][1] : acc[ai][1][3][1];
                bf16* ep = EDGE + ((size_t)(blk * 4 + j) * 2) * DFF + c0;
                v4u w; w.x = pk2(a0[0], a0[1]); w.y = pk2(a0[2], a0[3]); w.z = pk2(a1[0], a1[1]); w.w = pk2(a1[2], a1[3]); *(v4u*)ep = w;
                w.x = pk2(b0[0], b0[1]); w.y = pk2(b0[2], b0[3]); w.z = pk2(b1[0], b1[1]); w.w = pk2(b1[2], b1[3]); *(v4u*)(ep + DFF) = w;
            }
        }
        __builtin_amdgcn_sched_barrier(0);
#pragma unroll
        for (int n = 0; n < 2; ++n) {
            f32x4 wa[4], wb[4];
#pragma unroll
            for (int k = 0; k < 3; ++k) { wa[k] = *(const f32x4*)(cw + k * UPC + c0 + 4 * n); wb[k] = *(const f32x4*)(cw + k * UPC + DFF + c0 + 4 * n); }
            wa[3] = *(const f32x4*)(cb + c0 + 4 * n); wb[3] = *(const f32x4*)(cb + DFF + c0 + 4 * n);
            const f32x4 wae0 = wa[0] * e0, wae2 = wa[2] * e15, wbe0 = wb[0] * e0, wbe2 = wb[2] * e15;
#pragma unroll
            for (int ai = 0; ai < 2; ++ai) {
                v2u r[4];
                r[0] = act4<0>(acc[ai][0], acc[ai][1], n, wa, wb, wae0, wae2, wbe0, wbe2); r[1] = act4<1>(acc[ai][0], acc[ai][1], n, wa, wb, wae0, wae2, wbe0, wbe2);
                r[2] = act4<2>(acc[ai][0], acc[ai][1], n, wa, wb, wae0, wae2, wbe0, wbe2); r[3] = act4<3>(acc[ai][0], acc[ai][1], n, wa, wb, wae0, wae2, wbe0, wbe2);
#pragma unroll
                for (int m = 0; m < 4; ++m) *(v2u*)(ACT + act_off(row0 + ai * HALF + m * 16, c0 + 4 * n)) = r[m];
            }
            __builtin_amdgcn_sched_barrier(0);
        }
    }
};
struct EpiBranch {
    static constexpr bool PERM = true, CHAIN = true;
    const unsigned char* G; bf16* MERGED; int skip;
    static __device__ __forceinline__ void deq8(const v2u w, float (&g)[8]) {
        g[0] = (float)(w.x & 0xffu); g[1] = (float)((w.x >> 8) & 0xffu); g[2] = (float)((w.x >> 16) & 0xffu); g[3] = (float)(w.x >> 24);
        g[4] = (float)(w.y & 0xffu); g[5] = (float)((w.y >> 8) & 0xffu); g[6] = (float)((w.y >> 16) & 0xffu); g[7] = (float)(w.y >> 24);
#pragma unroll
        for (int e = 0; e < 8; ++e) g[e] = (g[e] + 0.5f) * (1.0f / 256.0f);
    }
    static __device__ __forceinline__ void deqs(const v2u w, float (&g)[8], float sc) {
        g[0] = (float)(w.x & 0xffu); g[1] = (float)((w.x >> 8) & 0xffu); g[2] = (float)((w.x >> 16) & 0xffu); g[3] = (float)(w.x >> 24);
        g[4] = (float)(w.y & 0xffu); g[5] = (float)((w.y >> 8) & 0xffu); g[6] = (float)((w.y >> 16) & 0xffu); g[7] = (float)(w.y >> 24);
        const float hb = 0.5f * sc;
#pragma unroll
        for (int e = 0; e < 8; ++e) g[e] = __builtin_fmaf(g[e], sc, hb);
    }
    __device__ __forceinline__ bool operator()(f32x4 (&acc)[2][2][4][2], const Unit& u, int wr, int wc, int fr, int fq) const {
        const int row0 = u.pm * BM + wr * 64 + fr, col0 = u.pn * BM + wc * 32 + 8 * fq, sub = u.sub;
        const int subn = sub < 3 ? sub + 1 : sub;
        if (skip) return sub == 3;
        const int wave = wr * 4 + wc, ln = fq * 16 + fr;
        const bool last = sub == 3;
        const float sg = last ? 127.5f / 65536.0f : 1.0f / 256.0f;
        v2u gv[2][4][2], hv[2][4][2];
#pragma unroll
        for (int ai = 0; ai < 2; ++ai)
#pragma unroll
            for (int m = 0; m < 4; ++m)
#pragma unroll
                for (int bj = 0; bj < 2; ++bj) { gv[ai][m][bj] = *(const v2u*)(G + gate_off(u.pm, sub * 8 + u.pn, wave, ai * 8 + m * 2 + bj, ln)); hv[ai][m][bj] = *(const v2u*)(G + gate_off(u.pm, subn * 8 + u.pn, wave, ai * 8 + m * 2 + bj, ln)); }
        __builtin_amdgcn_sched_barrier(0);
#pragma unroll
        for (int ai = 0; ai < 2; ++ai)
#pragma unroll
            for (int m = 0; m < 4; ++m)
#pragma unroll
                for (int bj = 0; bj < 2; ++bj) {
                    v2u hw = hv[ai][m][bj]; if (last) { hw.x = 0x7f7f7f7fu; hw.y = 0x7f7f7f7fu; }
                    float g[8], h[8]; deqs(gv[ai][m][bj], g, sg); deqs(hw, h, 1.0f / 256.0f);
#pragma unroll
                    for (int e = 0; e < 8; ++e) g[e] = g[e] * __builtin_amdgcn_rcpf(h[e]);
                    f32x4& v0 = acc[ai][bj][m][0]; f32x4& v1 = acc[ai][bj][m][1];
                    v0[0] *= g[0]; v0[1] *= g[1]; v0[2] *= g[2]; v0[3] *= g[3]; v1[0] *= g[4]; v1[1] *= g[5]; v1[2] *= g[6]; v1[3] *= g[7];
                    if (bj == 1) __builtin_amdgcn_sched_barrier(0);
                }
        if (last) {
#pragma unroll
            for (int ai = 0; ai < 2; ++ai)
#pragma unroll
                for (int m = 0; m < 4; ++m)
#pragma unroll
                    for (int bj = 0; bj < 2; ++bj) {
                        const f32x4 v0 = acc[ai][bj][m][0], v1 = acc[ai][bj][m][1];
                        v4u w; w.x = pg8::cvt_pk_bf16(v0[0], v0[1]); w.y = pg8::cvt_pk_bf16(v0[2], v0[3]); w.z = pg8::cvt_pk_bf16(v1[0], v1[1]); w.w = pg8::cvt_pk_bf16(v1[2], v1[3]);
                        *(v4u*)(MERGED + (size_t)(row0 + ai * HALF + m * 16) * 2048 + col0 + bj * HALF) = w;
                    }
        }
        return last;
    }
};
struct EpiResid {
    static constexpr bool PERM = false, CHAIN = false;
    float* X; const float* modl; int goff, skip;
    __device__ __forceinline__ void operator()(const f32x4 (&acc)[2][2][4][2], const Unit& u, int wr, int wc, int fr, int fq) const {
        if (skip) return;
        const int row0 = u.pm * BM + wr * 64 + fr, col0 = u.pn * BM + wc * 32 + 4 * fq;
        const float* gp = modl + (size_t)(u.pm < 64 ? (u.pm >> 4) : 4) * 12288 + goff + col0;
        f32x4 gv[2][2];
#pragma unroll
        for (int bj = 0; bj < 2; ++bj)
#pragma unroll
            for (int n = 0; n < 2; ++n) gv[bj][n] = *(const f32x4*)(gp + bj * HALF + n * 16);
#pragma unroll
        for (int ai = 0; ai < 2; ++ai) {
            f32x4 xv[4][2][2];
#pragma unroll
            for (int m = 0; m < 4; ++m)
#pragma unroll
                for (int bj = 0; bj < 2; ++bj)
#pragma unroll
                    for (int n = 0; n < 2; ++n) xv[m][bj][n] = *(const f32x4*)(X + (size_t)(row0 + ai * HALF + m * 16) * D + col0 + bj * HALF + n * 16);
#pragma unroll
            for (int m = 0; m < 4; ++m)
#pragma unroll
                for (int bj = 0; bj < 2; ++bj)
#pragma unroll
                    for (int n = 0; n < 2; ++n) *(f32x4*)(X + (size_t)(row0 + ai * HALF + m * 16) * D + col0 + bj * HALF + n * 16) = xv[m][bj][n] + gv[bj][n] * acc[ai][bj][m][n];
        }
    }
};

struct EpiPart {
    static constexpr bool PERM = false, CHAIN = false;
    float* PART; const float* modl; int goff;
    __device__ __forceinline__ int operator()(const f32x4 (&acc)[2][2][4][2], const Unit& u, int wr, int wc, int fr, int fq) const {
        const int row0 = (u.pm - 64) * BM + wr * 64 + fr, col0 = u.pn * BM + wc * 32 + 4 * fq;
        const float* gp = modl + (size_t)4 * 12288 + goff + col0;
        float* P = PART + (size_t)u.sub * MC * D;
        f32x4 gv[2][2];
#pragma unroll
        for (int bj = 0; bj < 2; ++bj)
#pragma unroll
            for (int n = 0; n < 2; ++n) gv[bj][n] = *(const f32x4*)(gp + bj * HALF + n * 16);
#pragma unroll
        for (int ai = 0; ai < 2; ++ai)
#pragma unroll
            for (int m = 0; m < 4; ++m)
#pragma unroll
                for (int bj = 0; bj < 2; ++bj)
#pragma unroll
                    for (int n = 0; n < 2; ++n) *(f32x4*)(P + (size_t)(row0 + ai * HALF + m * 16) * D + col0 + bj * HALF + n * 16) = gv[bj][n] * acc[ai][bj][m][n];
        return 32;
    }
};

constexpr int NPH = 11;
constexpr int N_PHASES = 1 + DEPTH * NPH + 1;

__global__ void __launch_bounds__(NWAVES * 64, 2) fwd_kernel(Args args) {
    extern __shared__ __attribute__((aligned(16))) unsigned char lds_raw[];
    Frame F;
    F.lds = (LAS unsigned char*)lds_raw;
    F.tid = threadIdx.x; F.lane = F.tid & 63; F.wave = __builtin_amdgcn_readfirstlane(F.tid >> 6);
    F.G = gridDim.x; F.bid = blockIdx.x; F.ws = args.ws; F.in = args.in;
#if defined(PROBE_K)
    F.variant = args.variant;
#else
    F.variant = 0;
#endif
    gu32* ctl = (gu32*)(args.ws + WS_CTL);
    for (int u = F.tid; u < (LDS_BYTES - LDSCTL_OFF) / 4; u += NWAVES * 64) ((LAS unsigned*)(F.lds + LDSCTL_OFF))[u] = 0u;
    __syncthreads();
    XcdBarrier bar; bar.bar = (unsigned*)(ctl + CW_BAR); bar.x = 0; bar.st = nullptr;
    if (!MK_PER_PHASE && args.ph_hi - args.ph_lo > 1) bar = xcd_barrier_post((unsigned*)(ctl + CW_BAR), (volatile LAS unsigned*)(F.lds + MISC_OFF) + 8);
    const int lo = args.ph_lo, hi = args.ph_hi;
#ifndef PH_MASK
#define PH_MASK 0xFFFF
#endif
#define EN(b) (((PH_MASK) >> (b)) & 1)
#define IN(k) (lo <= (k) && (k) < hi)
#define SEAM(k) do { if (!MK_PER_PHASE && IN((k) + 1)) xcd_barrier(bar); } while (0)

    if (EN(11) && IN(0)) { phase_mod(F); steal_convert(F, 0, 0, true); SEAM(0); }

    for (int l = 0; l < DEPTH; ++l) {
        const int p0 = 1 + l * NPH;
        const int nrows = (l == DEPTH - 1) ? ML : M;
        const int nMp = nrows / 256;
        const float* modl = (const float*)(F.ws + WS_MOD) + (size_t)l * 5 * 12288;
        const unsigned char* wb = F.ws + (size_t)(l & 1) * W_SPAN;
        const bool cv = l + 1 < DEPTH;
        if (EN(0) && IN(p0 + 0)) {
            if (l == 0) phase_norm<true>(F, l, F.in[I_NORM1] + (size_t)l * D, 0, 2048, M);
            else phase_norm<false>(F, l, F.in[I_NORM1] + (size_t)l * D, 0, 2048, M, true);
            SEAM(p0 + 0);
        }
        if (EN(1) && IN(p0 + 1)) {
            const bool two = (nrows == ML);
            {
                pg8::Gemm g{(const char*)(F.ws + WS_H), (const char*)(wb + WS_WIG), (size_t)256 * D * 2, 0, 0, (size_t)256 * D * 2, 0, D, D, D};
                pg8::TileOrder<1> S; S.init(M / 256, two ? 41 : NIG / 256, F.G, F.bid);
                EpiInGate E{(bf16*)(F.ws + WS_U), (float*)(F.ws + WS_DT), (unsigned char*)(F.ws + WS_G), F.in[I_BGATE] + (size_t)l * 4 * 2048, 0};
                pg8::gemm_phase(F.lds + RING_OFF, g, S, E);
            }
            if (two) {
                pg8::Gemm g{(const char*)(F.ws + WS_H), (const char*)(wb + WS_WIG) + (size_t)41 * 256 * D * 2, (size_t)256 * D * 2, 0, 0, (size_t)256 * D * 2, 0, D, D, D};
                pg8::TileOrder<1> S; S.init(ML / 256, 32, F.G, F.bid);
                EpiInGate E{(bf16*)(F.ws + WS_U), (float*)(F.ws + WS_DT), (unsigned char*)(F.ws + WS_G), F.in[I_BGATE] + (size_t)l * 4 * 2048, 41};
                pg8::gemm_phase(F.lds + RING_OFF, g, S, E);
            }
            if (cv) steal_convert(F, l + 1, 1 + l * 6 + 0, false);
            SEAM(p0 + 1);
        }
        if (EN(2) && IN(p0 + 2)) { phase_pre(F, l); SEAM(p0 + 2); }
        if (EN(3) && IN(p0 + 3)) {
            const int nscan = 192;
            const bool split = F.G > nscan;
            for (int id = F.bid; id < nscan; id += F.G) {
#ifndef NO_SSD
                if (id < 128) scan_unit<128, 64, true>(F, l, id >> 5, (id >> 1) & 15, id & 1);
                else
#endif
#ifndef NO_RET
                { const int j = id - 128; scan_unit<64, 128, false>(F, l, j >> 4, (j >> 1) & 7, j & 1); }
#else
                {}
#endif
            }
#ifndef NO_POOLG
            if (!split || F.bid >= nscan) {
                pg8::Gemm g{(const char*)(F.ws + WS_POOLED), (const char*)(wb + WS_WPOOL), (size_t)256 * 1024 * 2, (size_t)256 * 2, 0, (size_t)256 * 256 * 2, 0, 1024, 256, 256};
                pg8::TileOrder<1> S; S.init(M / 256, 4, split ? F.G - nscan : F.G, split ? F.bid - nscan : F.bid);
                EpiBf16<true> E{(bf16*)(F.ws + WS_YB) + YS_STRIDE, 1024, F.in[I_POOLS] + (size_t)l * 1024};
                pg8::gemm_phase(F.lds + RING_OFF, g, S, E);
                sc_phase(F, l, split ? F.bid - nscan : F.bid, split ? F.G - nscan : F.G);
            }
            if (cv) steal_convert(F, l + 1, 1 + l * 6 + 5, false);
#endif
            SEAM(p0 + 3);
        }
        if (EN(4) && IN(p0 + 4)) { phase_fin(F, l, nrows); SEAM(p0 + 4); }
        if (EN(5) && IN(p0 + 5)) {
            pg8::Gemm g{(const char*)(F.ws + WS_YB), (const char*)(wb + WS_WB), (size_t)256 * 1024 * 2, 0, YS_STRIDE * 2, (size_t)256 * 1024 * 2, (size_t)2048 * 1024 * 2, 64, 1024, 1024, (size_t)256 * 64 * 2};
            pg8::TileOrder<4> S; S.init(nMp, D / 256, F.G, F.bid, 8);
            EpiBranch E{(const unsigned char*)(F.ws + WS_G), (bf16*)(F.ws + WS_MERGED), F.variant & 128};
            pg8::gemm_phase(F.lds + RING_OFF, g, S, E);
            if (cv) steal_convert(F, l + 1, 1 + l * 6 + 1, false);
            SEAM(p0 + 5);
        }
        if (EN(6) && IN(p0 + 6)) {
            pg8::Gemm g{(const char*)(F.ws + WS_MERGED), (const char*)(wb + WS_WO), (size_t)256 * D * 2, 0, 0, (size_t)256 * D * 2, 0, D, D, D};
            pg8::TileOrder<1> S; S.init(ML / 256, D / 256, F.G, F.bid);
            EpiResid E{(float*)(F.ws + WS_X), modl, 4096, F.variant & 128};
            pg8::gemm_phase(F.lds + RING_OFF, g, S, E);
            if (nMp > ML / 256) {
                pg8::Gemm g2{(const char*)(F.ws + WS_MERGED), (const char*)(wb + WS_WO), (size_t)256 * D * 2, 0, (size_t)(D / 4) * 2, (size_t)256 * D * 2, (size_t)(D / 4) * 2, D, D, D / 4};
                pg8::SplitOrder<4> S2; S2.init(nMp - ML / 256, D / 256, ML / 256, F.G, F.bid);
                EpiPart E2{(float*)(F.ws + WS_PART), modl, 4096};
                pg8::gemm_phase(F.lds + RING_OFF, g2, S2, E2);
            }
            if (cv) steal_convert(F, l + 1, 1 + l * 6 + 2, false);
            SEAM(p0 + 6);
        }
        if (EN(7) && IN(p0 + 7)) { phase_norm<false>(F, l, F.in[I_NORM2] + (size_t)l * D, 6144, 8192, nrows, nrows > ML); SEAM(p0 + 7); }
        if (EN(8) && IN(p0 + 8)) {
            pg8::Gemm g{(const char*)(F.ws + WS_H), (const char*)(wb + WS_WUP), (size_t)256 * D * 2, 0, 0, (size_t)256 * D * 2, 0, D, D, D};
            pg8::TileOrder<1> S; S.init(nMp, UPC / 256, F.G, F.bid);
            EpiFfn E{(bf16*)(F.ws + WS_ACT), (bf16*)(F.ws + WS_UP), F.in[I_FFNCW] + (size_t)l * 3 * UPC, F.in[I_FFNCB] + (size_t)l * UPC};
            pg8::gemm_phase(F.lds + RING_OFF, g, S, E);
            if (cv) steal_convert(F, l + 1, 1 + l * 6 + 3, false);
            SEAM(p0 + 8);
        }
        if (EN(9) && IN(p0 + 9)) { phase_ffnfix(F, l, nrows); SEAM(p0 + 9); }
        if (EN(10) && IN(p0 + 10)) {
            pg8::Gemm g{(const char*)(F.ws + WS_ACT), (const char*)(wb + WS_WDN), (size_t)256 * DFF * 2, 0, 0, (size_t)256 * DFF * 2, 0, 64, DFF, DFF, (size_t)256 * 64 * 2};
            pg8::TileOrder<1> S; S.init(ML / 256, D / 256, F.G, F.bid, 2);
            EpiResid E{(float*)(F.ws + WS_X), modl, 10240, F.variant & 128};
            pg8::gemm_phase(F.lds + RING_OFF, g, S, E);
            if (nMp > ML / 256) {
                pg8::Gemm g2{(const char*)(F.ws + WS_ACT), (const char*)(wb + WS_WDN), (size_t)256 * DFF * 2, 0, (size_t)(DFF / 4 / 64) * 256 * 64 * 2, (size_t)256 * DFF * 2, (size_t)(DFF / 4) * 2, 64, DFF, DFF / 4, (size_t)256 * 64 * 2};
                pg8::SplitOrder<4> S2; S2.init(nMp - ML / 256, D / 256, ML / 256, F.G, F.bid);
                EpiPart E2{(float*)(F.ws + WS_PART), modl, 10240};
                pg8::gemm_phase(F.lds + RING_OFF, g2, S2, E2);
            }
            if (cv) steal_convert(F, l + 1, 1 + l * 6 + 4, true);
            SEAM(p0 + 10);
        }
    }
    if (EN(12) && IN(N_PHASES - 1)) {
        phase_final(F, args.out);
    }
#undef IN
#undef SEAM
}

extern "C" void kernel_launch(void* const* d_in, const int* in_sizes, int n_in, void* d_out, int out_size, void* d_ws, size_t ws_size, hipStream_t stream) {
    static int grid = 0;
    if (grid == 0) {
        if (n_in != 28 || in_sizes[0] != ML * D || out_size != ML * D || ws_size < WS_END) { fprintf(stderr, "kernel_launch: unexpected shapes (n_in %d, in0 %d, out %d, ws %zu < %zu); nothing launched\n", n_in, n_in > 0 ? in_sizes[0] : -1, out_size, ws_size, (size_t)WS_END); grid = -1; return; }
        int dev = 0, cus = 0, per_cu = 0;
        if (hipGetDevice(&dev) != hipSuccess || hipDeviceGetAttribute(&cus, hipDeviceAttributeMultiprocessorCount, dev) != hipSuccess) { fprintf(stderr, "kernel_launch: device query failed\n"); grid = -1; return; }
        if (hipFuncSetAttribute((const void*)fwd_kernel, hipFuncAttributeMaxDynamicSharedMemorySize, LDS_BYTES) != hipSuccess) { fprintf(stderr, "kernel_launch: hipFuncSetAttribute failed\n"); grid = -1; return; }
        if (hipOccupancyMaxActiveBlocksPerMultiprocessor(&per_cu, (const void*)fwd_kernel, NWAVES * 64, LDS_BYTES) != hipSuccess || per_cu < 1)
            fprintf(stderr, "kernel_launch: note: occupancy query reports %d workgroups per CU\n", per_cu);
        (void)hipGetLastError();
        grid = cus;
    }
    if (grid < 0) return;
    if (hipMemsetAsync((char*)d_ws + WS_CTL, 0, CTL_ZERO_BYTES, stream) != hipSuccess) { fprintf(stderr, "kernel_launch: memset failed\n"); return; }
    Args a{};
    for (int i = 0; i < 28; ++i) a.in[i] = (const float*)d_in[i];
    a.out = (float*)d_out; a.ws = (unsigned char*)d_ws;
#if defined(PROBE_K)
    a.ph_lo = 0; a.ph_hi = N_PHASES;
    hipLaunchKernelGGL(fwd_kernel, dim3(grid), dim3(NWAVES * 64), LDS_BYTES, stream, a);
    for (int rep = 0; rep < PROBE_REPS; ++rep) for (int l = 0; l < DEPTH; ++l) { a.ph_lo = 1 + l * NPH + PROBE_K; a.ph_hi = a.ph_lo + 1; a.variant = PROBE_VARIANT; hipLaunchKernelGGL(fwd_kernel, dim3(grid), dim3(NWAVES * 64), LDS_BYTES, stream, a); }
#elif MK_PER_PHASE
    for (int p = 0; p < N_PHASES; ++p) { a.ph_lo = p; a.ph_hi = p + 1; hipLaunchKernelGGL(fwd_kernel, dim3(grid), dim3(NWAVES * 64), LDS_BYTES, stream, a); }
#else
    a.ph_lo = 0; a.ph_hi = N_PHASES;
    hipLaunchKernelGGL(fwd_kernel, dim3(grid), dim3(NWAVES * 64), LDS_BYTES, stream, a);
#endif
    const hipError_t le = hipPeekAtLastError();
    if (le != hipSuccess) fprintf(stderr, "kernel_launch: launch failed: %s\n", hipGetErrorName(le));
}
```

Measured before the change: 12.46 ms.

## Store residual stream in bf16, widen epilogue stores, cache rope table in LDS

After: 12.13 ms. -2.7%, faster.

```diff
diff --git a/kernel.hip b/kernel.hip
--- a/kernel.hip
+++ b/kernel.hip
@@ -22,13 +22,17 @@
 struct Gemm { const char* A; const char* B; size_t a_tile, a_pn, a_sub, b_tile, b_sub; int lda, ldb, K; size_t kstepA = (size_t)(BK * 2); };
 
 template <int NSUB> struct TileOrder {
-    int nM, nN, nwg, G, c, wgm;
-    __device__ __forceinline__ void init(int nM_, int nN_, int G_, int c_, int wgm_ = 4) { nM = nM_; nN = nN_; nwg = nM * nN; G = G_; c = c_; wgm = wgm_; }
+    int nM, nN, nwg, G, c, wgm, basex, g8, nig;
+    __device__ __forceinline__ void init(int nM_, int nN_, int G_, int c_, int wgm_ = 4) { nM = nM_; nN = nN_; nwg = nM * nN; G = G_; c = c_; wgm = wgm_; nig = wgm * nN;
+        const int q = nwg / NXCD, r = nwg % NXCD, xcd = c % NXCD; basex = (xcd < r ? xcd * (q + 1) : r * (q + 1) + (xcd - r) * q) + c / NXCD; g8 = (G % NXCD == 0) ? G / NXCD : 0; }
     __device__ __forceinline__ bool next(int i, Unit& u) const {
-        const int sub = i % NSUB; const long L = (long)(i / NSUB) * G + c; if (L >= nwg) return false;
-        int wgid = (int)L; { const int q = nwg / NXCD, r = nwg % NXCD, xcd = wgid % NXCD, off = wgid / NXCD; wgid = (xcd < r ? xcd * (q + 1) : r * (q + 1) + (xcd - r) * q) + off; }
-        const int nig = wgm * nN, gid = wgid / nig, fm = gid * wgm, gsz = (nM - fm) < wgm ? (nM - fm) : wgm;
-        u.pm = fm + ((wgid % nig) % gsz); u.pn = (wgid % nig) / gsz; u.sub = sub; return true;
+        const int sub = i % NSUB, t = i / NSUB; const long L = (long)t * G + c; if (L >= nwg) return false;
+        int wgid;
+        if (g8) wgid = basex + t * g8;
+        else { wgid = (int)L; const int q = nwg / NXCD, r = nwg % NXCD, xcd = wgid % NXCD, off = wgid / NXCD; wgid = (xcd < r ? xcd * (q + 1) : r * (q + 1) + (xcd - r) * q) + off; }
+        const int gid = wgid / nig, rem = wgid - gid * nig, fm = gid * wgm, gsz = (nM - fm) < wgm ? (nM - fm) : wgm;
+        const int pn = rem / gsz;
+        u.pm = fm + (rem - pn * gsz); u.pn = pn; u.sub = sub; return true;
     }
 };
 
@@ -214,6 +218,8 @@
 __device__ __forceinline__ float bf1(unsigned short b) { return __builtin_bit_cast(float, (unsigned)b << 16); }
 __device__ __forceinline__ void unpack8(const v4u w, float (&f)[8]) { f[0] = bflo(w.x); f[1] = bfhi(w.x); f[2] = bflo(w.y); f[3] = bfhi(w.y); f[4] = bflo(w.z); f[5] = bfhi(w.z); f[6] = bflo(w.w); f[7] = bfhi(w.w); }
 __device__ __forceinline__ v4u pack8(const float (&f)[8]) { v4u w; w.x = pk2(f[0], f[1]); w.y = pk2(f[2], f[3]); w.z = pk2(f[4], f[5]); w.w = pk2(f[6], f[7]); return w; }
+__device__ __forceinline__ f32x4 unpack4(const v2u w) { return (f32x4){bflo(w.x), bfhi(w.x), bflo(w.y), bfhi(w.y)}; }
+__device__ __forceinline__ v2u pack4(const f32x4 v) { v2u o; o.x = pk2(v.x, v.y); o.y = pk2(v.z, v.w); return o; }
 __device__ __forceinline__ float sigmoidf_(float x) { return __builtin_amdgcn_rcpf(1.0f + __expf(-x)); }
 __device__ __forceinline__ float siluf_(float x) { return x * sigmoidf_(x); }
 __device__ __forceinline__ float softplusf_(float x) { return fmaxf(x, 0.f) + log1pf(expf(-fabsf(x))); }
@@ -410,19 +416,26 @@
     }
 }
 
+#define NC(j) (512 * ((j) >> 1) + 8 * F.lane + 4 * ((j) & 1))
+__device__ __forceinline__ v4u join8(const v2u a, const v2u b) { v4u w; w.x = a.x; w.y = a.y; w.z = b.x; w.w = b.y; return w; }
 template <bool FIRST>
 __device__ __forceinline__ void phase_norm(Frame& F, int l, const float* nw, int sh_off, int sc_off, int nrows, bool addpart = false) {
     frame_refresh(F);
-    float* X = (float*)(F.ws + WS_X); bf16* H = (bf16*)(F.ws + WS_H); const float* MOD = (const float*)(F.ws + WS_MOD);
+    bf16* X = (bf16*)(F.ws + WS_X); bf16* H = (bf16*)(F.ws + WS_H); const float* MOD = (const float*)(F.ws + WS_MOD);
     const int gw = F.bid * NWAVES + F.wave, NGW = F.G * NWAVES;
     for (int row = gw; row < nrows; row += NGW) {
-        const float* src = FIRST ? (row < ML ? F.in[I_X] + (size_t)row * D : F.in[I_CTX] + (size_t)(row - ML) * D) : X + (size_t)row * D;
+        const float* src = row < ML ? F.in[I_X] + (size_t)row * D : F.in[I_CTX] + (size_t)(row - ML) * D;
         f32x4 v[8]; float ss = 0.f;
 #pragma unroll
-        for (int j = 0; j < 8; ++j) { v[j] = *(const f32x4*)(src + 256 * j + 4 * F.lane); ss += (v[j].x * v[j].x + v[j].y * v[j].y) + (v[j].z * v[j].z + v[j].w * v[j].w); }
+        for (int k = 0; k < 4; ++k) {
+            if (FIRST) { v[2 * k] = *(const f32x4*)(src + NC(2 * k)); v[2 * k + 1] = *(const f32x4*)(src + NC(2 * k + 1)); }
+            else { const v4u w = *(const v4u*)(X + (size_t)row * D + NC(2 * k)); v2u lo, hi; lo.x = w.x; lo.y = w.y; hi.x = w.z; hi.y = w.w; v[2 * k] = unpack4(lo); v[2 * k + 1] = unpack4(hi); }
+        }
+#pragma unroll
+        for (int j = 0; j < 8; ++j) ss += (v[j].x * v[j].x + v[j].y * v[j].y) + (v[j].z * v[j].z + v[j].w * v[j].w);
         if (FIRST) {
 #pragma unroll
-            for (int j = 0; j < 8; ++j) *(f32x4*)(X + (size_t)row * D + 256 * j + 4 * F.lane) = v[j];
+            for (int k = 0; k < 4; ++k) *(v4u*)(X + (size_t)row * D + NC(2 * k)) = join8(pack4(v[2 * k]), pack4(v[2 * k + 1]));
         }
         if (!FIRST && addpart && row >= ML) {
             const float* P = (const float*)(F.ws + WS_PART) + (size_t)(row - ML) * D;
@@ -430,33 +443,42 @@
 #pragma unroll
             for (int j = 0; j < 8; ++j) {
 #pragma unroll
-                for (int sp = 0; sp < 4; ++sp) v[j] += *(const f32x4*)(P + (size_t)sp * MC * D + 256 * j + 4 * F.lane);
-                *(f32x4*)(X + (size_t)row * D + 256 * j + 4 * F.lane) = v[j];
+                for (int sp = 0; sp < 4; ++sp) v[j] += *(const f32x4*)(P + (size_t)sp * MC * D + NC(j));
                 ss += (v[j].x * v[j].x + v[j].y * v[j].y) + (v[j].z * v[j].z + v[j].w * v[j].w);
             }
+#pragma unroll
+            for (int k = 0; k < 4; ++k) *(v4u*)(X + (size_t)row * D + NC(2 * k)) = join8(pack4(v[2 * k]), pack4(v[2 * k + 1]));
         }
         const float rs = rsqrtf(wave_sum(ss) * (1.0f / D) + EPS);
         const float* mv = MOD + ((size_t)l * 5 + mod_vec(row)) * 12288;
 #pragma unroll
-        for (int j = 0; j < 8; ++j) { const int c = 256 * j + 4 * F.lane;
-            const f32x4 w = *(const f32x4*)(nw + c), sh = *(const f32x4*)(mv + sh_off + c), sc = *(const f32x4*)(mv + sc_off + c);
-            const f32x4 y = v[j] * rs * w; const f32x4 h = y * (sc + 1.0f) + sh;
-            v2u o; o.x = pk2(h.x, h.y); o.y = pk2(h.z, h.w); *(v2u*)(H + (size_t)row * D + c) = o; }
+        for (int k = 0; k < 4; ++k) {
+            v2u o[2];
+#pragma unroll
+            for (int t = 0; t < 2; ++t) { const int j = 2 * k + t, c = NC(j);
+                const f32x4 w = *(const f32x4*)(nw + c), sh = *(const f32x4*)(mv + sh_off + c), sc = *(const f32x4*)(mv + sc_off + c);
+                const f32x4 y = v[j] * rs * w; const f32x4 h = y * (sc + 1.0f) + sh;
+                o[t].x = pk2(h.x, h.y); o[t].y = pk2(h.z, h.w); }
+            *(v4u*)(H + (size_t)row * D + NC(2 * k)) = join8(o[0], o[1]);
+        }
     }
 }
 __device__ __forceinline__ void phase_final(Frame& F, float* out) {
     frame_refresh(F);
-    const float* X = (const float*)(F.ws + WS_X); const float* nw = F.in[I_FNW];
+    const bf16* X = (const bf16*)(F.ws + WS_X); const float* nw = F.in[I_FNW];
     const int gw = F.bid * NWAVES + F.wave, NGW = F.G * NWAVES;
     for (int row = gw; row < ML; row += NGW) {
         f32x4 v[8]; float ss = 0.f;
 #pragma unroll
-        for (int j = 0; j < 8; ++j) { v[j] = *(const f32x4*)(X + (size_t)row * D + 256 * j + 4 * F.lane); ss += (v[j].x * v[j].x + v[j].y * v[j].y) + (v[j].z * v[j].z + v[j].w * v[j].w); }
+        for (int k = 0; k < 4; ++k) { const v4u w = *(const v4u*)(X + (size_t)row * D + NC(2 * k)); v2u lo, hi; lo.x = w.x; lo.y = w.y; hi.x = w.z; hi.y = w.w; v[2 * k] = unpack4(lo); v[2 * k + 1] = unpack4(hi); }
+#pragma unroll
+        for (int j = 0; j < 8; ++j) ss += (v[j].x * v[j].x + v[j].y * v[j].y) + (v[j].z * v[j].z + v[j].w * v[j].w);
         const float rs = rsqrtf(wave_sum(ss) * (1.0f / D) + EPS);
 #pragma unroll
-        for (int j = 0; j < 8; ++j) { const int c = 256 * j + 4 * F.lane; *(f32x4*)(out + (size_t)row * D + c) = v[j] * rs * *(const f32x4*)(nw + c); }
-    }
-}
+        for (int j = 0; j < 8; ++j) { const int c = NC(j); *(f32x4*)(out + (size_t)row * D + c) = v[j] * rs * *(const f32x4*)(nw + c); }
+    }
+}
+#undef NC
 
 __device__ __forceinline__ v4u ldrow(const bf16* base, int row, int ld, int col, bool ok) { return ok ? *(const v4u*)(base + (size_t)row * ld + col) : (v4u){0u, 0u, 0u, 0u}; }
 __device__ __forceinline__ void ld8f(const float* p, float (&f)[8]) { const f32x4 a = *(const f32x4*)p, b = *(const f32x4*)(p + 4); f[0] = a.x; f[1] = a.y; f[2] = a.z; f[3] = a.w; f[4] = b.x; f[5] = b.y; f[6] = b.z; f[7] = b.w; }
@@ -528,6 +550,9 @@
     const bf16* U = (const bf16*)(F.ws + WS_U);
     bf16* XBCA = (bf16*)(F.ws + WS_XBCA); bf16* RQK = (bf16*)(F.ws + WS_RQK); bf16* YB2 = (bf16*)(F.ws + WS_YB) + 2 * YS_STRIDE; bf16* POOLED = (bf16*)(F.ws + WS_POOLED);
     const float* ROPE = (const float*)(F.ws + WS_ROPE);
+    LAS float* ropeL = (LAS float*)F.lds;
+    for (int i = F.tid; i < 2048; i += NWAVES * 64) ropeL[i] = ROPE[i];
+    __syncthreads();
     const int gw = F.bid * NWAVES + F.wave, NGW = F.G * NWAVES, lane = F.lane;
     constexpr int NRB = M / 32;
     constexpr int T_CUM = (M / 64) * 2, T_XBC = NRB * 4, T_POOL = NRB * 2, T_ROPE = NRB;
@@ -587,7 +612,7 @@
                     const int rr = r8 + k; float x1[8], x2[8], o1[8], o2[8]; unpack8(b1[k], x1); unpack8(b2[k], x2);
                     if (rr < ML) {
                         const int t = rr - s0, pos = part == 0 ? (t >> 6) : (t & 63);
-                        const float* rp = ROPE + (size_t)(pos * 16 + sub * 8) * 2;
+                        const LAS float* rp = ropeL + (pos * 16 + sub * 8) * 2;
 #pragma unroll
                         for (int e = 0; e < 8; ++e) { const float cs = rp[2 * e], sn = rp[2 * e + 1]; o1[e] = (x1[e] * cs - x2[e] * sn) * scl; o2[e] = (x1[e] * sn + x2[e] * cs) * scl; }
                     } else {
@@ -851,7 +876,7 @@
 }
 
 using pg8::f32x4; using pg8::Unit; using pg8::HALF; using pg8::BM;
-__device__ __forceinline__ size_t gate_off(int pm, int gt, int wave, int frag, int lane) { return ((((size_t)pm * 32 + gt) * 8 + wave) * 16 + frag) * 512 + (size_t)lane * 8; }
+__device__ __forceinline__ size_t gate_off(int pm, int gt, int wave, int frag, int lane) { return ((((size_t)pm * 32 + gt) * 8 + wave) * 8 + frag) * 1024 + (size_t)lane * 16; }
 struct EpiInGate {
     static constexpr bool PERM = true, CHAIN = false;
     bf16* U; float* DT; unsigned char* G; const float* bg; int pn0;
@@ -885,7 +910,7 @@
 #pragma unroll
             for (int ai = 0; ai < 2; ++ai)
 #pragma unroll
-                for (int m = 0; m < 4; ++m) { unsigned char* rowp = G + gate_off(u.pm, pn - 41, wr * 4 + wc, ai * 8 + m * 2, fq * 16 + fr);
+                for (int m = 0; m < 4; ++m) { unsigned char* rowp = G + gate_off(u.pm, pn - 41, wr * 4 + wc, ai * 4 + m, fq * 16 + fr); v4u w4;
 #pragma unroll
                     for (int bj = 0; bj < 2; ++bj) {
                         unsigned q[8];
@@ -894,7 +919,8 @@
                             const float e0 = __builtin_amdgcn_exp2f(__builtin_fmaf(acc[ai][bj][m][0][e], -1.44269504f, bv[bj][0][e])), e1 = __builtin_amdgcn_exp2f(__builtin_fmaf(acc[ai][bj][m][1][e], -1.44269504f, bv[bj][1][e]));
                             q[e] = (unsigned)__builtin_amdgcn_rcpf(__builtin_fmaf(e0, QC, QC)); q[4 + e] = (unsigned)__builtin_amdgcn_rcpf(__builtin_fmaf(e1, QC, QC)); }
                         v2u w; w.x = q[0] | (q[1] << 8) | (q[2] << 16) | (q[3] << 24); w.y = q[4] | (q[5] << 8) | (q[6] << 16) | (q[7] << 24);
-                        *(v2u*)(rowp + bj * 512) = w; } }
+                        if (bj == 0) { w4.x = w.x; w4.y = w.y; } else { w4.z = w.x; w4.w = w.y; } }
+                    *(v4u*)rowp = w4; }
         }
     }
 };
@@ -961,6 +987,7 @@
             }
         }
         __builtin_amdgcn_sched_barrier(0);
+        v2u op[2][4];
 #pragma unroll
         for (int n = 0; n < 2; ++n) {
             f32x4 wa[4], wb[4];
@@ -974,7 +1001,10 @@
                 r[0] = act4<0>(acc[ai][0], acc[ai][1], n, wa, wb, wae0, wae2, wbe0, wbe2); r[1] = act4<1>(acc[ai][0], acc[ai][1], n, wa, wb, wae0, wae2, wbe0, wbe2);
                 r[2] = act4<2>(acc[ai][0], acc[ai][1], n, wa, wb, wae0, wae2, wbe0, wbe2); r[3] = act4<3>(acc[ai][0], acc[ai][1], n, wa, wb, wae0, wae2, wbe0, wbe2);
 #pragma unroll
-                for (int m = 0; m < 4; ++m) *(v2u*)(ACT + act_off(row0 + ai * HALF + m * 16, c0 + 4 * n)) = r[m];
+                for (int m = 0; m < 4; ++m) {
+                    if (n == 0) op[ai][m] = r[m];
+                    else { v4u w; w.x = op[ai][m].x; w.y = op[ai][m].y; w.z = r[m].x; w.w = r[m].y; *(v4u*)(ACT + act_off(row0 + ai * HALF + m * 16, c0)) = w; }
+                }
             }
             __builtin_amdgcn_sched_barrier(0);
         }
@@ -1003,13 +1033,12 @@
         const int wave = wr * 4 + wc, ln = fq * 16 + fr;
         const bool last = sub == 3;
         const float sg = last ? 127.5f / 65536.0f : 1.0f / 256.0f;
-        v2u gv[2][4][2], hv[2][4][2];
+        v4u gv4[2][4], hv4[2][4];
 #pragma unroll
         for (int ai = 0; ai < 2; ++ai)
 #pragma unroll
             for (int m = 0; m < 4; ++m)
-#pragma unroll
-                for (int bj = 0; bj < 2; ++bj) { gv[ai][m][bj] = *(const v2u*)(G + gate_off(u.pm, sub * 8 + u.pn, wave, ai * 8 + m * 2 + bj, ln)); hv[ai][m][bj] = *(const v2u*)(G + gate_off(u.pm, subn * 8 + u.pn, wave, ai * 8 + m * 2 + bj, ln)); }
+                { gv4[ai][m] = *(const v4u*)(G + gate_off(u.pm, sub * 8 + u.pn, wave, ai * 4 + m, ln)); hv4[ai][m] = *(const v4u*)(G + gate_off(u.pm, subn * 8 + u.pn, wave, ai * 4 + m, ln)); }
         __builtin_amdgcn_sched_barrier(0);
 #pragma unroll
         for (int ai = 0; ai < 2; ++ai)
@@ -1017,8 +1046,9 @@
             for (int m = 0; m < 4; ++m)
 #pragma unroll
                 for (int bj = 0; bj < 2; ++bj) {
-                    v2u hw = hv[ai][m][bj]; if (last) { hw.x = 0x7f7f7f7fu; hw.y = 0x7f7f7f7fu; }
-                    float g[8], h[8]; deqs(gv[ai][m][bj], g, sg); deqs(hw, h, 1.0f / 256.0f);
+                    v2u gw, hw; gw.x = bj ? gv4[ai][m].z : gv4[ai][m].x; gw.y = bj ? gv4[ai][m].w : gv4[ai][m].y; hw.x = bj ? hv4[ai][m].z : hv4[ai][m].x; hw.y = bj ? hv4[ai][m].w : hv4[ai][m].y;
+                    if (last) { hw.x = 0x7f7f7f7fu; hw.y = 0x7f7f7f7fu; }
+                    float g[8], h[8]; deqs(gw, g, sg); deqs(hw, h, 1.0f / 256.0f);
 #pragma unroll
                     for (int e = 0; e < 8; ++e) g[e] = g[e] * __builtin_amdgcn_rcpf(h[e]);
                     f32x4& v0 = acc[ai][bj][m][0]; f32x4& v1 = acc[ai][bj][m][1];
@@ -1041,32 +1071,33 @@
     }
 };
 struct EpiResid {
-    static constexpr bool PERM = false, CHAIN = false;
-    float* X; const float* modl; int goff, skip;
+    static constexpr bool PERM = true, CHAIN = false;
+    bf16* X; const float* modl; int goff, skip;
     __device__ __forceinline__ void operator()(const f32x4 (&acc)[2][2][4][2], const Unit& u, int wr, int wc, int fr, int fq) const {
         if (skip) return;
-        const int row0 = u.pm * BM + wr * 64 + fr, col0 = u.pn * BM + wc * 32 + 4 * fq;
+        const int row0 = u.pm * BM + wr * 64 + fr, col0 = u.pn * BM + wc * 32 + 8 * fq;
         const float* gp = modl + (size_t)(u.pm < 64 ? (u.pm >> 4) : 4) * 12288 + goff + col0;
         f32x4 gv[2][2];
 #pragma unroll
         for (int bj = 0; bj < 2; ++bj)
 #pragma unroll
-            for (int n = 0; n < 2; ++n) gv[bj][n] = *(const f32x4*)(gp + bj * HALF + n * 16);
+            for (int n = 0; n < 2; ++n) gv[bj][n] = *(const f32x4*)(gp + bj * HALF + 4 * n);
 #pragma unroll
         for (int ai = 0; ai < 2; ++ai) {
-            f32x4 xv[4][2][2];
+            v4u xv[4][2];
 #pragma unroll
             for (int m = 0; m < 4; ++m)
 #pragma unroll
-                for (int bj = 0; bj < 2; ++bj)
-#pragma unroll
-                    for (int n = 0; n < 2; ++n) xv[m][bj][n] = *(const f32x4*)(X + (size_t)(row0 + ai * HALF + m * 16) * D + col0 + bj * HALF + n * 16);
+                for (int bj = 0; bj < 2; ++bj) xv[m][bj] = *(const v4u*)(X + (size_t)(row0 + ai * HALF + m * 16) * D + col0 + bj * HALF);
 #pragma unroll
             for (int m = 0; m < 4; ++m)
 #pragma unroll
-                for (int bj = 0; bj < 2; ++bj)
-#pragma unroll
-                    for (int n = 0; n < 2; ++n) *(f32x4*)(X + (size_t)(row0 + ai * HALF + m * 16) * D + col0 + bj * HALF + n * 16) = xv[m][bj][n] + gv[bj][n] * acc[ai][bj][m][n];
+                for (int bj = 0; bj < 2; ++bj) {
+                    v2u lo; lo.x = xv[m][bj].x; lo.y = xv[m][bj].y; v2u hi; hi.x = xv[m][bj].z; hi.y = xv[m][bj].w;
+                    const v2u a = pack4(unpack4(lo) + gv[bj][0] * acc[ai][bj][m][0]), b = pack4(unpack4(hi) + gv[bj][1] * acc[ai][bj][m][1]);
+                    v4u w; w.x = a.x; w.y = a.y; w.z = b.x; w.w = b.y;
+                    *(v4u*)(X + (size_t)(row0 + ai * HALF + m * 16) * D + col0 + bj * HALF) = w;
+                }
         }
     }
 };
@@ -1192,7 +1223,7 @@
         if (EN(6) && IN(p0 + 6)) {
             pg8::Gemm g{(const char*)(F.ws + WS_MERGED), (const char*)(wb + WS_WO), (size_t)256 * D * 2, 0, 0, (size_t)256 * D * 2, 0, D, D, D};
             pg8::TileOrder<1> S; S.init(ML / 256, D / 256, F.G, F.bid);
-            EpiResid E{(float*)(F.ws + WS_X), modl, 4096, F.variant & 128};
+            EpiResid E{(bf16*)(F.ws + WS_X), modl, 4096, F.variant & 128};
             pg8::gemm_phase(F.lds + RING_OFF, g, S, E);
             if (nMp > ML / 256) {
                 pg8::Gemm g2{(const char*)(F.ws + WS_MERGED), (const char*)(wb + WS_WO), (size_t)256 * D * 2, 0, (size_t)(D / 4) * 2, (size_t)256 * D * 2, (size_t)(D / 4) * 2, D, D, D / 4};
@@ -1216,7 +1247,7 @@
         if (EN(10) && IN(p0 + 10)) {
             pg8::Gemm g{(const char*)(F.ws + WS_ACT), (const char*)(wb + WS_WDN), (size_t)256 * DFF * 2, 0, 0, (size_t)256 * DFF * 2, 0, 64, DFF, DFF, (size_t)256 * 64 * 2};
             pg8::TileOrder<1> S; S.init(ML / 256, D / 256, F.G, F.bid, 2);
-            EpiResid E{(float*)(F.ws + WS_X), modl, 10240, F.variant & 128};
+            EpiResid E{(bf16*)(F.ws + WS_X), modl, 10240, F.variant & 128};
             pg8::gemm_phase(F.lds + RING_OFF, g, S, E);
             if (nMp > ML / 256) {
                 pg8::Gemm g2{(const char*)(F.ws + WS_ACT), (const char*)(wb + WS_WDN), (size_t)256 * DFF * 2, 0, (size_t)(DFF / 4 / 64) * 256 * 64 * 2, (size_t)256 * DFF * 2, (size_t)(DFF / 4) * 2, 64, DFF, DFF / 4, (size_t)256 * 64 * 2};
```
